# Kernel optimization log

Hardware: AMD Instinct MI355X
Metric: run time of the kernel (lower is better)

Reference implementation:

```python
"""One inference step of a hybrid prefix-context diffusion / flow-matching trunk (DEPTH layers).

Each layer (same weights for context and latent tokens):
  x += 1/2 * gate1 * SwiGLU_1(adaLN_1(x))                       (macaron half-step FFN)
  u  = adaLN_2(x);  [a_val,a_gate | B,C,h | q,k,v | g_a,g_b,g_c] = u @ W_in   (one combined projection)
     branch A: Conformer conv module  (GLU -> depthwise conv w31 -> LayerNorm -> swish -> pointwise to D)
     branch B: short gated conv       (B * dwconv_w3(C * h) -> pointwise to D)
     branch C: 2-D neighbourhood attention (QK-norm, learned 2-D relative bias) whose softmax also
               covers all context keys; context queries attend densely to context keys only
     m  = sig(g_a)*y_a + sig(g_b)*y_b + sig(g_c)*y_c ;  x += gate2 * (m @ W_merge)
  x += 1/2 * gate3 * SwiGLU_2(adaLN_3(x))
adaLN_i(x) = RMSNorm(x)*(1+scale_i)+shift_i with (shift,scale,gate) = SiLU(cond) @ W_ada + b_ada,
cond = c for latent tokens and the learned constant c_ctx for context tokens.

Inputs:
  x_prompt (BATCH, SEQ, D_MODEL)          context tokens of new requests (group i)
  x_sample (DEC_BATCH, DEC_SEQ, D_MODEL)  noisy latent tokens on a GRID_W-wide grid (group ii)
  cache_k, cache_v (DEC_BATCH, DEPTH, PAST_LEN, N_HEADS, HEAD_DIM)  cached context keys (QK-normed) / values
  c (DEC_BATCH, D_MODEL), c_ctx (D_MODEL,) and per-layer weights stacked along a leading DEPTH axis.
Outputs (tuple):
  y_prompt (BATCH, SEQ, D_MODEL), y_sample (DEC_BATCH, DEC_SEQ, D_MODEL),
  new_k (BATCH, DEPTH, SEQ, N_HEADS, HEAD_DIM), new_v (BATCH, DEPTH, SEQ, N_HEADS, HEAD_DIM)
"""
import jax, jax.numpy as jnp
from jax import lax
import numpy as np

D_MODEL = 1024
BATCH = 32
SEQ = 256
DEPTH = 2
DEC_BATCH = 8
DEC_SEQ = 4096
PAST_LEN = 512

GRID_W = 64
D_A = 512
CONV_A = 31
D_B = 512
CONV_B = 3
N_HEADS = 8
HEAD_DIM = 64
D_C = N_HEADS * HEAD_DIM
WIN_ROWS = 8
WIN_COLS = 16
Q_BLOCK_COLS = 16
K_BLOCK_COLS = 32
N_COL_BLOCKS = GRID_W // Q_BLOCK_COLS
D_FF = 2816
N_MOD = 9
N_IN = 2 * D_A + 3 * D_B + 3 * D_C + 3 * D_MODEL
CTX_Q_BLOCK = 128
EPS = 1e-6
NEG_INF = -1e30


def _rms(x, g):
    xf = x.astype(jnp.float32)
    y = xf * lax.rsqrt(jnp.mean(jnp.square(xf), axis=-1, keepdims=True) + EPS)
    return (y * g.astype(jnp.float32)).astype(x.dtype)


def _layer_norm(x, g, b):
    xf = x.astype(jnp.float32)
    mu = jnp.mean(xf, axis=-1, keepdims=True)
    xc = xf - mu
    y = xc * lax.rsqrt(jnp.mean(jnp.square(xc), axis=-1, keepdims=True) + EPS)
    return (y * g.astype(jnp.float32) + b.astype(jnp.float32)).astype(x.dtype)


def _swiglu(u, w_gate, w_up, w_down):
    return (jax.nn.silu(u @ w_gate) * (u @ w_up)) @ w_down


def _modulation(cvec, w_ada, b_ada):
    m = (jax.nn.silu(cvec) @ w_ada + b_ada).reshape(cvec.shape[0], N_MOD, D_MODEL)
    return [m[:, i][:, None, :] for i in range(N_MOD)]


def _dwconv(x, w, b=None):
    k = w.shape[0]
    y = lax.conv_general_dilated(
        x, w[:, None, :].astype(x.dtype), window_strides=(1,),
        padding=[(k // 2, k // 2)], dimension_numbers=('NWC', 'WIO', 'NWC'),
        feature_group_count=x.shape[-1])
    return y if b is None else y + b


def _project(u, w_in):
    sizes = [D_A, D_A, D_B, D_B, D_B, D_C, D_C, D_C, D_MODEL, D_MODEL]
    idx = [int(i) for i in np.cumsum(sizes)]
    return jnp.split(u @ w_in, idx, axis=-1)


def _heads(t):
    return t.reshape(*t.shape[:-1], N_HEADS, HEAD_DIM)


def _context_attention(q, k, v):
    b, t = q.shape[:2]
    scale = HEAD_DIM ** -0.5
    qb = q.reshape(b, t // CTX_Q_BLOCK, CTX_Q_BLOCK, N_HEADS, HEAD_DIM).transpose(1, 0, 2, 3, 4)

    def block(qi):
        s = jnp.einsum('bqhd,bkhd->bhqk', qi, k).astype(jnp.float32) * scale
        p = jax.nn.softmax(s, axis=-1).astype(v.dtype)
        return jnp.einsum('bhqk,bkhd->bqhd', p, v)

    o = lax.map(block, qb)
    return o.transpose(1, 0, 2, 3, 4).reshape(b, t, D_C)


def _neighbourhood_attention(q, k, v, k_ctx, v_ctx, rpb):
    b, t = q.shape[:2]
    rows = t // GRID_W
    kr = min(WIN_ROWS, rows)
    n_loc = kr * K_BLOCK_COLS
    scale = HEAD_DIM ** -0.5
    qg = q.reshape(b, rows, N_COL_BLOCKS, Q_BLOCK_COLS, N_HEADS, HEAD_DIM)
    kg = k.reshape(b, rows, GRID_W, N_HEADS, HEAD_DIM)
    vg = v.reshape(b, rows, GRID_W, N_HEADS, HEAD_DIM)
    q_cols = np.arange(GRID_W).reshape(N_COL_BLOCKS, Q_BLOCK_COLS)
    win_start = np.clip(q_cols - WIN_COLS // 2, 0, GRID_W - WIN_COLS)
    blk_start = np.clip(np.arange(N_COL_BLOCKS) * Q_BLOCK_COLS - WIN_COLS // 2, 0, GRID_W - K_BLOCK_COLS)
    k_cols = blk_start[:, None] + np.arange(K_BLOCK_COLS)
    kc = k_cols[:, None, :]
    col_valid = (kc >= win_start[..., None]) & (kc < win_start[..., None] + WIN_COLS)
    mask = jnp.asarray(np.broadcast_to(col_valid[:, :, None, :],
                                       (N_COL_BLOCKS, Q_BLOCK_COLS, kr, K_BLOCK_COLS))
                       .reshape(N_COL_BLOCKS, Q_BLOCK_COLS, n_loc))
    dc = np.clip(kc - q_cols[..., None], -(WIN_COLS - 1), WIN_COLS - 1) + WIN_COLS - 1
    col_bias = rpb[:, :, dc]

    def row(r):
        rs = jnp.clip(r - kr // 2, 0, rows - kr)
        k_rows = lax.dynamic_slice_in_dim(kg, rs, kr, axis=1)
        v_rows = lax.dynamic_slice_in_dim(vg, rs, kr, axis=1)
        k_loc = jnp.take(k_rows, k_cols, axis=2).transpose(0, 2, 1, 3, 4, 5).reshape(
            b, N_COL_BLOCKS, n_loc, N_HEADS, HEAD_DIM)
        v_loc = jnp.take(v_rows, k_cols, axis=2).transpose(0, 2, 1, 3, 4, 5).reshape(
            b, N_COL_BLOCKS, n_loc, N_HEADS, HEAD_DIM)
        dr = rs + jnp.arange(kr) - r + WIN_ROWS - 1
        bias = jnp.take(col_bias, dr, axis=1).transpose(0, 2, 3, 1, 4).reshape(
            N_HEADS, N_COL_BLOCKS, Q_BLOCK_COLS, n_loc)
        qr = lax.dynamic_index_in_dim(qg, r, axis=1, keepdims=False)
        s_loc = jnp.einsum('bjqhd,bjkhd->bhjqk', qr, k_loc).astype(jnp.float32) * scale \
            + bias.astype(jnp.float32)
        s_loc = jnp.where(mask, s_loc, NEG_INF)
        s_ctx = jnp.einsum('bjqhd,bphd->bhjqp', qr, k_ctx).astype(jnp.float32) * scale
        p = jax.nn.softmax(jnp.concatenate([s_loc, s_ctx], axis=-1), axis=-1).astype(v.dtype)
        o = jnp.einsum('bhjqk,bjkhd->bjqhd', p[..., :n_loc], v_loc) \
            + jnp.einsum('bhjqp,bphd->bjqhd', p[..., n_loc:], v_ctx)
        return o.reshape(b, GRID_W, N_HEADS, HEAD_DIM)

    o = lax.map(row, jnp.arange(rows))
    return o.transpose(1, 0, 2, 3, 4).reshape(b, t, D_C)


def _layer(x, mods, p, ctx_kv):
    sh1, sc1, g1, sh2, sc2, g2, sh3, sc3, g3 = mods
    u = _rms(x, p['g_ff1']) * (1 + sc1) + sh1
    x = x + 0.5 * g1 * _swiglu(u, p['w_ff1_gate'], p['w_ff1_up'], p['w_ff1_down'])

    u = _rms(x, p['g_mix']) * (1 + sc2) + sh2
    a_val, a_gate, b_g, c_g, h_b, q, k, v, ga, gb, gc = _project(u, p['w_in'])
    ha = _dwconv(a_val * jax.nn.sigmoid(a_gate), p['conv_a_w'], p['conv_a_b'])
    ya = jax.nn.silu(_layer_norm(ha, p['ln_a_g'], p['ln_a_b'])) @ p['w_a_out']
    yb = (b_g * _dwconv(c_g * h_b, p['conv_b_w'])) @ p['w_b_out']
    q = _rms(_heads(q), p['q_norm_g'])
    k = _rms(_heads(k), p['k_norm_g'])
    v = _heads(v)
    if ctx_kv is None:
        o = _context_attention(q, k, v)
        new_kv = (k, v)
    else:
        o = _neighbourhood_attention(q, k, v, ctx_kv[0], ctx_kv[1], p['rpb'])
        new_kv = None
    yc = o @ p['w_c_out']
    m = jax.nn.sigmoid(ga) * ya + jax.nn.sigmoid(gb) * yb + jax.nn.sigmoid(gc) * yc
    x = x + g2 * (m @ p['w_merge'])

    u = _rms(x, p['g_ff2']) * (1 + sc3) + sh3
    x = x + 0.5 * g3 * _swiglu(u, p['w_ff2_gate'], p['w_ff2_up'], p['w_ff2_down'])
    return x, new_kv


def setup_inputs(seed: int = 0) -> dict:
    key = jax.random.key(seed)
    ks = jax.random.split(key, 32)
    f32 = jnp.float32

    def nrm(k, shape, scale):
        return jax.random.normal(k, shape, f32) * scale

    L, D = DEPTH, D_MODEL
    return {
        "x_prompt": nrm(ks[0], (BATCH, SEQ, D), 1.0),
        "x_sample": nrm(ks[1], (DEC_BATCH, DEC_SEQ, D), 1.0),
        "cache_k": nrm(ks[2], (DEC_BATCH, DEPTH, PAST_LEN, N_HEADS, HEAD_DIM), 1.0),
        "cache_v": nrm(ks[3], (DEC_BATCH, DEPTH, PAST_LEN, N_HEADS, HEAD_DIM), 1.0),
        "c": nrm(ks[4], (DEC_BATCH, D), 1.0),
        "c_ctx": nrm(ks[5], (D,), 1.0),
        "w_ada": nrm(ks[6], (L, D, N_MOD * D), 0.5 * D ** -0.5),
        "b_ada": nrm(ks[7], (L, N_MOD * D), 0.02),
        "g_ff1": 1.0 + nrm(ks[8], (L, D), 0.02),
        "w_ff1_gate": nrm(ks[9], (L, D, D_FF), D ** -0.5),
        "w_ff1_up": nrm(ks[10], (L, D, D_FF), D ** -0.5),
        "w_ff1_down": nrm(ks[11], (L, D_FF, D), D_FF ** -0.5),
        "g_mix": 1.0 + nrm(ks[12], (L, D), 0.02),
        "w_in": nrm(ks[13], (L, D, N_IN), D ** -0.5),
        "conv_a_w": nrm(ks[14], (L, CONV_A, D_A), CONV_A ** -0.5),
        "conv_a_b": nrm(ks[15], (L, D_A), 0.02),
        "ln_a_g": 1.0 + nrm(ks[16], (L, D_A), 0.02),
        "ln_a_b": nrm(ks[17], (L, D_A), 0.02),
        "w_a_out": nrm(ks[18], (L, D_A, D), D_A ** -0.5),
        "conv_b_w": nrm(ks[19], (L, CONV_B, D_B), CONV_B ** -0.5),
        "w_b_out": nrm(ks[20], (L, D_B, D), D_B ** -0.5),
        "q_norm_g": 1.0 + nrm(ks[21], (L, HEAD_DIM), 0.02),
        "k_norm_g": 1.0 + nrm(ks[22], (L, HEAD_DIM), 0.02),
        "rpb": nrm(ks[23], (L, N_HEADS, 2 * WIN_ROWS - 1, 2 * WIN_COLS - 1), 0.1),
        "w_c_out": nrm(ks[24], (L, D_C, D), D_C ** -0.5),
        "w_merge": nrm(ks[25], (L, D, D), D ** -0.5),
        "g_ff2": 1.0 + nrm(ks[26], (L, D), 0.02),
        "w_ff2_gate": nrm(ks[27], (L, D, D_FF), D ** -0.5),
        "w_ff2_up": nrm(ks[28], (L, D, D_FF), D ** -0.5),
        "w_ff2_down": nrm(ks[29], (L, D_FF, D), D_FF ** -0.5),
    }


def reference(x_prompt, x_sample, cache_k, cache_v, c, c_ctx, w_ada, b_ada,
              g_ff1, w_ff1_gate, w_ff1_up, w_ff1_down, g_mix, w_in,
              conv_a_w, conv_a_b, ln_a_g, ln_a_b, w_a_out, conv_b_w, w_b_out,
              q_norm_g, k_norm_g, rpb, w_c_out, w_merge,
              g_ff2, w_ff2_gate, w_ff2_up, w_ff2_down):
    h_ctx = x_prompt
    h_lat = x_sample
    new_ks = []
    new_vs = []
    for l in range(DEPTH):
        p = {
            'g_ff1': g_ff1[l], 'w_ff1_gate': w_ff1_gate[l], 'w_ff1_up': w_ff1_up[l],
            'w_ff1_down': w_ff1_down[l], 'g_mix': g_mix[l], 'w_in': w_in[l],
            'conv_a_w': conv_a_w[l], 'conv_a_b': conv_a_b[l], 'ln_a_g': ln_a_g[l],
            'ln_a_b': ln_a_b[l], 'w_a_out': w_a_out[l], 'conv_b_w': conv_b_w[l],
            'w_b_out': w_b_out[l], 'q_norm_g': q_norm_g[l], 'k_norm_g': k_norm_g[l],
            'rpb': rpb[l], 'w_c_out': w_c_out[l], 'w_merge': w_merge[l],
            'g_ff2': g_ff2[l], 'w_ff2_gate': w_ff2_gate[l], 'w_ff2_up': w_ff2_up[l],
            'w_ff2_down': w_ff2_down[l],
        }
        mods_ctx = _modulation(c_ctx[None, :], w_ada[l], b_ada[l])
        mods_lat = _modulation(c, w_ada[l], b_ada[l])
        h_ctx, kv = _layer(h_ctx, mods_ctx, p, None)
        new_ks.append(kv[0])
        new_vs.append(kv[1])
        h_lat, _ = _layer(h_lat, mods_lat, p, (cache_k[:, l], cache_v[:, l]))
    new_k = jnp.stack(new_ks, axis=1)
    new_v = jnp.stack(new_vs, axis=1)
    return (h_ctx, h_lat, new_k, new_v)
```

## Files before the change

kernel.hip:

```cpp
#include <hip/hip_runtime.h>
#include <hip/hip_cooperative_groups.h>
#include <cstdio>
#include <cstdint>
namespace cg = cooperative_groups;

#define LAS __attribute__((address_space(3)))
typedef unsigned short bf16_t;
typedef short bf16x8 __attribute__((ext_vector_type(8)));
typedef short s16x4 __attribute__((ext_vector_type(4)));
typedef float f32x4 __attribute__((ext_vector_type(4)));
typedef unsigned u32x4 __attribute__((ext_vector_type(4)));
typedef unsigned u32x2 __attribute__((ext_vector_type(2)));

constexpr int DM = 1024, NCTX = 8192, NLAT = 32768, MTOK = NCTX + NLAT;
constexpr int DFF = 2816, NIN = 7168, NMODV = 9, MODW = 9 * 1024;
constexpr int NWAVES = 8, NTHR = 512;
constexpr float EPS = 1e-6f;

constexpr size_t MiB = 1u << 20;
constexpr size_t WS_MODS = 1 * MiB;
constexpr size_t WS_W = 2 * MiB;
constexpr size_t W_GU1 = WS_W, W_D1 = W_GU1 + 11 * MiB, W_IN = W_D1 + 11 * MiB / 2, W_B = W_IN + 14 * MiB, W_C = W_B + MiB, W_A = W_C + MiB,
                 W_M = W_A + MiB, W_GU2 = W_M + 2 * MiB, W_D2 = W_GU2 + 11 * MiB;
constexpr size_t WS_U = 54 * MiB, WS_H = 134 * MiB;
constexpr size_t WS_BG = 134 * MiB, WS_Q = 174 * MiB, WS_AOUT = 214 * MiB, WS_GLU = 254 * MiB, WS_CH = 294 * MiB, WS_K = 334 * MiB, WS_V = 374 * MiB;
constexpr size_t WS_GS = 254 * MiB;
constexpr size_t GS_STRIDE = 80 * MiB / 2, BR_STRIDE = 40 * MiB / 2, WO_STRIDE = MiB / 2;
constexpr size_t WS_CK = 494 * MiB, WS_CV = 502 * MiB, WS_END = 510 * MiB;
static_assert(W_D2 + 11 * MiB / 2 <= WS_U, "weights fit");
constexpr int LDS_BYTES = 147456;
constexpr int FOLD_ROW0 = 128 * 256;
constexpr size_t WS_PART = 414 * MiB;

__device__ __forceinline__ unsigned f2bf(float f) { unsigned u = __builtin_bit_cast(unsigned, f); return (u + 0x7fffu + ((u >> 16) & 1u)) >> 16; }
__device__ __forceinline__ unsigned pk2(float lo, float hi) { return f2bf(lo) | (f2bf(hi) << 16); }
typedef float f32x2_t __attribute__((ext_vector_type(2))); typedef __bf16 bf16x2_t __attribute__((ext_vector_type(2)));
__device__ __forceinline__ unsigned cvt_pk_bf16(float lo, float hi) { f32x2_t v = {lo, hi}; bf16x2_t b = __builtin_convertvector(v, bf16x2_t); return __builtin_bit_cast(unsigned, b); }
__device__ __forceinline__ float bflo(unsigned w) { return __uint_as_float(w << 16); }
__device__ __forceinline__ float bfhi(unsigned w) { return __uint_as_float(w & 0xffff0000u); }
__device__ __forceinline__ float sigmoidf_(float x) { return __builtin_amdgcn_rcpf(1.f + __expf(-x)); }
__device__ __forceinline__ float siluf_(float x) { return x * sigmoidf_(x); }
__device__ __forceinline__ float wave_sum(float v) {
#pragma unroll
    for (int o = 1; o < 64; o <<= 1) v += __shfl_xor(v, o);
    return v;
}
__device__ __forceinline__ int opaque_zero() { int z; asm volatile("s_mov_b32 %0, 0" : "=s"(z)); return z; }
__device__ __forceinline__ int opaque_vzero() { int z; asm volatile("v_mov_b32 %0, 0" : "=v"(z)); return z; }
template <class T> __device__ __forceinline__ T* launder_ptr(T* p) { T* r; asm volatile("s_mov_b64 %0, %1" : "=s"(r) : "s"(p)); return r; }
#define LDS_WAIT() asm volatile("s_waitcnt lgkmcnt(0)" ::: "memory")

namespace pg8 {
#define PG8_LAS __attribute__((address_space(3)))
constexpr int BM = 256, BK = 64, HALF = 128, HTB = HALF * BK * 2, STAGE_BYTES = 8 * HTB, NXCD = 8, WGM = 8;
__device__ __forceinline__ int lds_byte(int r, int c) { const int st = (r >> 4) * 2 + (c >> 5), rr = r & 15, cc = c & 31, ob = rr * 64 + cc * 2; return st * 1024 + (ob ^ (((ob >> 9) & 1) << 5)); }
__device__ __forceinline__ void stage_rc(int b, int& R, int& C) { const int st = b / 1024, sb = b % 1024, swz = sb ^ (((sb >> 9) & 1) << 5); R = (st >> 1) * 16 + swz / 64; C = (st & 1) * 32 + (swz % 64) / 2; }
__device__ __forceinline__ int perm32(int rho) { const int n = rho >> 4, i = rho & 15; return 8 * (i >> 2) + 4 * n + (i & 3); }

struct Unit { int pm, pn, seg, kb, nkt, part, slot; };
struct Gemm { const bf16_t* A; const bf16_t* Bt; size_t segA, segB; int M, N, K; };

struct Order {
    int nM, nN, nwg, G, c, nseg, nt, split, nMf;
    __device__ void init(int M, int N, int K, int G_, int c_, int nseg_, int split_) { nM = M / BM; nN = N / BM; nwg = nM * nN; G = G_; c = c_; nseg = nseg_; nt = K / BK;
        split = (split_ && nseg_ == 1 && (nwg % G_) * 2 == G_ && (nt % 4) == 0 && G_ % 16 == 0 && ((G_ / 2) % nN) == 0) ? 1 : 0; nMf = split ? nM - (G_ / 2) / nN : nM; }
    __device__ bool next(int i, Unit& u) const {
        const int tile = i / nseg, seg = i - tile * nseg;
        u.seg = seg; u.kb = 0; u.nkt = nt; u.part = 0; u.slot = 0;
        const int nwf = nMf * nN;
        if (split && tile == nwf / G) { const int pair = (c >> 4) * 8 + (c & 7), half = (c >> 3) & 1;
            u.pm = nMf + pair / nN; u.pn = pair % nN; u.kb = half * (nt >> 1); u.nkt = nt >> 1; u.part = 1 + half; u.slot = pair; return true; }
        const long L = (long)tile * G + c; if (L >= nwf) return false;
        int wgid = (int)L; { const int q = nwf / NXCD, r = nwf % NXCD, xcd = wgid % NXCD, off = wgid / NXCD; wgid = (xcd < r ? xcd * (q + 1) : r * (q + 1) + (xcd - r) * q) + off; }
        const int nig = WGM * nN, gid = wgid / nig, fm = gid * WGM, gsz = (nMf - fm) < WGM ? (nMf - fm) : WGM;
        u.pm = fm + ((wgid % nig) % gsz); u.pn = (wgid % nig) / gsz; return true;
    }
};

template <class Epi, bool ALIGN_EPI, bool SP2>
__device__ __forceinline__ void gemm_phase(PG8_LAS unsigned char* lds, const Gemm g, const Order& S, const Epi& E) {
    const int tid = threadIdx.x + opaque_vzero(), wid = __builtin_amdgcn_readfirstlane(tid >> 6), lane = tid & 63, wr = wid >> 2, wc = wid & 3, fr = lane & 15, fq = lane >> 4;
    const int K = g.K;
    unsigned voffA[2], voffB[2];
#pragma unroll
    for (int i = 0; i < 2; ++i) { int R, C; stage_rc(tid * 16 + i * 8192, R, C); const int Rb = Epi::PERM ? ((R & ~31) + perm32(R & 31)) : R;
        voffA[i] = (unsigned)(R * K + C) * 2u; voffB[i] = (unsigned)(Rb * K + C) * 2u; }
    const size_t kstep = (size_t)(BK * 2);
    const size_t hstep = (size_t)HALF * K * 2;
    const size_t tstep = 2 * hstep;
    const unsigned ldsw = (unsigned)wid * 1024u;
    const int aoff = lds_byte(wr * 64 + fr, fq * 8), boff = lds_byte(wc * 32 + fr, fq * 8);
#define PG8_SA(b, h) (((b) * 2 + (h)) * HTB)
#define PG8_SB(b, h) ((4 + (b) * 2 + (h)) * HTB)
#define PG8_STAGE(bufoff, gbase, voff) do { _Pragma("unroll") for (int _i = 0; _i < 2; ++_i) \
        __builtin_amdgcn_global_load_lds((const unsigned*)((const char*)(gbase) + (voff)[_i]), (PG8_LAS unsigned*)(lds + (bufoff) + ldsw + _i * 8192), 16, 0, 0); } while (0)
#define PG8_LDA(dst, b, h) do { _Pragma("unroll") for (int m = 0; m < 4; ++m) _Pragma("unroll") for (int k = 0; k < 2; ++k) dst[m][k] = *(const PG8_LAS bf16x8*)(lds + PG8_SA(b, h) + aoff + m * 2048 + k * 1024); } while (0)
#define PG8_LDB(dst, b, h) do { _Pragma("unroll") for (int n = 0; n < 2; ++n) _Pragma("unroll") for (int k = 0; k < 2; ++k) dst[n][k] = *(const PG8_LAS bf16x8*)(lds + PG8_SB(b, h) + boff + n * 2048 + k * 1024); } while (0)
#define PG8_MMA(ai, bj, At, Bt) do { __builtin_amdgcn_s_setprio(1); _Pragma("unroll") for (int m = 0; m < 4; ++m) _Pragma("unroll") for (int n = 0; n < 2; ++n) _Pragma("unroll") for (int k = 0; k < 2; ++k) \
        acc[ai][bj][m][n] = __builtin_amdgcn_mfma_f32_16x16x32_bf16(Bt[n][k], At[m][k], acc[ai][bj][m][n], 0, 0, 0); __builtin_amdgcn_s_setprio(0); } while (0)
#define PG8_WAIT_V(n) asm volatile("s_waitcnt vmcnt(" #n ")" ::: "memory")
#define PG8_WAIT_L(n) asm volatile("s_waitcnt lgkmcnt(" #n ")" ::: "memory")
#define PG8_BAR __builtin_amdgcn_s_barrier()
#define PG8_SCHED __builtin_amdgcn_sched_barrier(0)
    Unit cur, nxt; int ui = 0;
    if (!S.next(0, cur)) return;
    f32x4 acc[2][2][4][2];
#pragma unroll
    for (int a = 0; a < 2; ++a)
#pragma unroll
        for (int b = 0; b < 2; ++b)
#pragma unroll
            for (int m = 0; m < 4; ++m)
#pragma unroll
                for (int n = 0; n < 2; ++n) acc[a][b][m][n] = (f32x4){0.f, 0.f, 0.f, 0.f};
    bf16x8 At[4][2], B0[2][2], B1[2][2];
    const char* cA = (const char*)(g.A + cur.seg * g.segA) + (size_t)cur.pm * tstep + (size_t)cur.kb * kstep; const char* cB = (const char*)(g.Bt + cur.seg * g.segB) + (size_t)cur.pn * tstep + (size_t)cur.kb * kstep;
    if constexpr (SP2) {
        PG8_STAGE(PG8_SB(0, 0), cB, voffB); PG8_STAGE(PG8_SB(0, 1), cB + hstep, voffB); PG8_STAGE(PG8_SA(0, 0), cA, voffA); PG8_STAGE(PG8_SA(0, 1), cA + hstep, voffA);
        if (wr == 1) PG8_BAR;
        PG8_WAIT_V(2); PG8_BAR;
        PG8_STAGE(PG8_SB(1, 0), cB + kstep, voffB); PG8_STAGE(PG8_SA(1, 0), cA + kstep, voffA); PG8_STAGE(PG8_SB(1, 1), cB + hstep + kstep, voffB);
        PG8_WAIT_V(6); PG8_BAR;
    } else {
        PG8_STAGE(PG8_SB(0, 0), cB, voffB); PG8_STAGE(PG8_SA(0, 0), cA, voffA); PG8_STAGE(PG8_SB(0, 1), cB + hstep, voffB); PG8_STAGE(PG8_SA(0, 1), cA + hstep, voffA);
        if (wr == 1) PG8_BAR;
        PG8_WAIT_V(4); PG8_BAR;
        PG8_STAGE(PG8_SB(1, 0), cB + kstep, voffB); PG8_STAGE(PG8_SA(1, 0), cA + kstep, voffA); PG8_STAGE(PG8_SB(1, 1), cB + hstep + kstep, voffB);
        PG8_WAIT_V(6); PG8_BAR;
    }
    for (;;) {
        const bool has_next = S.next(ui + 1, nxt);
        const char* nA = has_next ? (const char*)(g.A + nxt.seg * g.segA) + (size_t)nxt.pm * tstep + (size_t)nxt.kb * kstep : cA; const char* nB = has_next ? (const char*)(g.Bt + nxt.seg * g.segB) + (size_t)nxt.pn * tstep + (size_t)nxt.kb * kstep : cB;
        const int nt = cur.nkt;
        for (int t = 0; t < nt; t += 2) {
            const bool last = (t == nt - 2);
            const char* a1 = cA + (size_t)(t + 1) * kstep;
            const char* a2 = last ? nA : cA + (size_t)(t + 2) * kstep; const char* b2 = last ? nB : cB + (size_t)(t + 2) * kstep;
            const char* a3 = a2 + kstep; const char* b3 = b2 + kstep;
            if constexpr (SP2) {
            PG8_LDB(B0, 0, 0); PG8_LDB(B1, 0, 1); PG8_SCHED; PG8_LDA(At, 0, 0); PG8_STAGE(PG8_SA(1, 1), a1 + hstep, voffA);
            PG8_WAIT_V(8); PG8_WAIT_L(0); PG8_BAR; PG8_MMA(0, 0, At, B0); PG8_MMA(0, 1, At, B1); PG8_BAR; PG8_SCHED;
            PG8_LDA(At, 0, 1); PG8_STAGE(PG8_SB(0, 0), b2, voffB); PG8_STAGE(PG8_SB(0, 1), b2 + hstep, voffB); PG8_STAGE(PG8_SA(0, 0), a2, voffA);
            PG8_WAIT_V(8); PG8_WAIT_L(0); PG8_BAR; PG8_MMA(1, 0, At, B0); PG8_MMA(1, 1, At, B1); PG8_BAR; PG8_SCHED;
            PG8_LDB(B0, 1, 0); PG8_LDB(B1, 1, 1); PG8_SCHED; PG8_LDA(At, 1, 0); PG8_STAGE(PG8_SA(0, 1), a2 + hstep, voffA);
            PG8_WAIT_V(8); PG8_WAIT_L(0); PG8_BAR; PG8_MMA(0, 0, At, B0); PG8_MMA(0, 1, At, B1); PG8_BAR; PG8_SCHED;
            PG8_LDA(At, 1, 1); PG8_STAGE(PG8_SB(1, 0), b3, voffB); PG8_STAGE(PG8_SB(1, 1), b3 + hstep, voffB); PG8_STAGE(PG8_SA(1, 0), a3, voffA);
            PG8_WAIT_V(8); PG8_WAIT_L(0); PG8_BAR; PG8_MMA(1, 0, At, B0); PG8_MMA(1, 1, At, B1); PG8_BAR; PG8_SCHED;
            } else {
            PG8_LDB(B0, 0, 0); PG8_SCHED; PG8_LDA(At, 0, 0); PG8_STAGE(PG8_SA(1, 1), a1 + hstep, voffA);
            PG8_WAIT_L(8); PG8_BAR; PG8_WAIT_L(0); PG8_MMA(0, 0, At, B0); PG8_BAR; PG8_SCHED;
            PG8_LDB(B1, 0, 1); PG8_STAGE(PG8_SB(0, 0), b2, voffB);
            PG8_BAR; PG8_WAIT_L(0); PG8_MMA(0, 1, At, B1); PG8_BAR;
            PG8_LDA(At, 0, 1); PG8_STAGE(PG8_SA(0, 0), a2, voffA);
            PG8_BAR; PG8_WAIT_L(0); PG8_MMA(1, 0, At, B0); PG8_BAR; PG8_SCHED;
            PG8_STAGE(PG8_SB(0, 1), b2 + hstep, voffB);
            PG8_WAIT_V(6); PG8_BAR; PG8_MMA(1, 1, At, B1); PG8_BAR;
            PG8_LDB(B0, 1, 0); PG8_SCHED; PG8_LDA(At, 1, 0); PG8_STAGE(PG8_SA(0, 1), a2 + hstep, voffA);
            PG8_WAIT_L(8); PG8_BAR; PG8_WAIT_L(0); PG8_MMA(0, 0, At, B0); PG8_BAR; PG8_SCHED;
            PG8_LDB(B1, 1, 1); PG8_STAGE(PG8_SB(1, 0), b3, voffB);
            PG8_BAR; PG8_WAIT_L(0); PG8_MMA(0, 1, At, B1); PG8_BAR;
            PG8_LDA(At, 1, 1); PG8_STAGE(PG8_SA(1, 0), a3, voffA);
            PG8_BAR; PG8_WAIT_L(0); PG8_MMA(1, 0, At, B0); PG8_BAR; PG8_SCHED;
            PG8_STAGE(PG8_SB(1, 1), b3 + hstep, voffB);
            PG8_WAIT_V(6); PG8_BAR; PG8_MMA(1, 1, At, B1); PG8_BAR;
            }
        }
        if constexpr (ALIGN_EPI) { if (wr == 0) PG8_BAR; }
        E(acc, cur, wr, wc, fr, fq);
        if (!has_next) break;
#pragma unroll
        for (int a = 0; a < 2; ++a)
#pragma unroll
            for (int b = 0; b < 2; ++b)
#pragma unroll
                for (int m = 0; m < 4; ++m)
#pragma unroll
                    for (int n = 0; n < 2; ++n) acc[a][b][m][n] = (f32x4){0.f, 0.f, 0.f, 0.f};
        cur = nxt; cA = nA; cB = nB; ++ui;
        if constexpr (ALIGN_EPI) { if (wr == 1) PG8_BAR; }
    }
    PG8_WAIT_V(0);
    if constexpr (!ALIGN_EPI) { if (wr == 0) PG8_BAR; }
    PG8_BAR;
#undef PG8_SA
#undef PG8_SB
#undef PG8_STAGE
#undef PG8_LDA
#undef PG8_LDB
#undef PG8_MMA
#undef PG8_WAIT_V
#undef PG8_WAIT_L
#undef PG8_BAR
#undef PG8_SCHED
}

typedef f32x4 Acc[2][2][4][2];

__device__ __forceinline__ u32x4 pack8(const f32x4 a, const f32x4 b) {
    u32x4 w; w.x = cvt_pk_bf16(a[0], a[1]); w.y = cvt_pk_bf16(a[2], a[3]); w.z = cvt_pk_bf16(b[0], b[1]); w.w = cvt_pk_bf16(b[2], b[3]); return w;
}

struct EpiSwiGLU {
    static constexpr bool PERM = true;
    bf16_t* H;
    __device__ __forceinline__ void operator()(const Acc& acc, const Unit& u, int wr, int wc, int fr, int fq) const {
        const int row0 = u.pm * BM + wr * 64 + fr, col0 = u.pn * HALF + wc * 32 + 8 * fq;
#pragma unroll
        for (int ai = 0; ai < 2; ++ai)
#pragma unroll
            for (int m = 0; m < 4; ++m) {
                bf16_t* rowp = H + (size_t)(row0 + ai * HALF + m * 16) * DFF + col0;
                f32x4 h0, h1;
#pragma unroll
                for (int j = 0; j < 4; ++j) { h0[j] = siluf_(acc[ai][0][m][0][j]) * acc[ai][1][m][0][j]; h1[j] = siluf_(acc[ai][0][m][1][j]) * acc[ai][1][m][1][j]; }
                *(u32x4*)rowp = pack8(h0, h1);
                __builtin_amdgcn_sched_barrier(0);
            }
    }
};

struct EpiResid {
    static constexpr bool PERM = false;
    float* out; const float* gate; long long pdelta; int half;
    __device__ __forceinline__ void operator()(const Acc& acc, const Unit& u, int wr, int wc, int fr, int fq) const {
        const int v = u.pm < 32 ? 0 : 1 + ((u.pm - 32) >> 4);
        const float* gv = gate + (size_t)v * MODW;
        const int col0 = u.pn * BM + wc * 32 + 4 * fq;
        f32x4 g[2][2];
#pragma unroll
        for (int bj = 0; bj < 2; ++bj)
#pragma unroll
            for (int n = 0; n < 2; ++n) g[bj][n] = *(const f32x4*)(gv + col0 + bj * HALF + n * 16) * (half ? 0.5f : 1.0f);
        const bool p2 = u.part == 2;
        const long long boff = p2 ? pdelta + 4ll * ((long long)u.slot * (BM * BM) + wc * 32 + 4 * fq)
                                  : 4ll * ((long long)u.pm * BM * DM + col0);
        const int pitch = p2 ? BM : DM;
        float* base = (float*)((char*)out + boff);
#pragma unroll
        for (int ai = 0; ai < 2; ++ai)
#pragma unroll
            for (int m = 0; m < 4; ++m) {
                float* pr = base + (size_t)(ai * HALF + wr * 64 + m * 16 + fr) * pitch;
#pragma unroll
                for (int bj = 0; bj < 2; ++bj)
#pragma unroll
                    for (int n = 0; n < 2; ++n) {
                        f32x4 x = *(const f32x4*)(pr + bj * HALF + n * 16);
                        if (p2) x = (f32x4){0.f, 0.f, 0.f, 0.f};
                        *(f32x4*)(pr + bj * HALF + n * 16) = x + g[bj][n] * acc[ai][bj][m][n];
                    }
                __builtin_amdgcn_sched_barrier(0);
            }
    }
};

struct EpiWin {
    static constexpr bool PERM = true;
    bf16_t *GLU, *CH, *BG, *Q, *Kb, *Vb; const float *qg, *kg; float *newk, *newv; int layer;
    __device__ __forceinline__ void operator()(const Acc& acc, const Unit& u, int wr, int wc, int fr, int fq) const {
        const int row0 = u.pm * BM + wr * 64 + fr, cw = wc * 32 + 8 * fq, pn = u.pn;
        if (pn < 8) {
            bf16_t* O = (pn < 4 ? GLU : CH); const int col0 = (pn & 3) * HALF + cw;
#pragma unroll
            for (int ai = 0; ai < 2; ++ai)
#pragma unroll
                for (int m = 0; m < 4; ++m) {
                    f32x4 h0, h1;
                    if (pn < 4) {
#pragma unroll
                        for (int j = 0; j < 4; ++j) { h0[j] = acc[ai][0][m][0][j] * sigmoidf_(acc[ai][1][m][0][j]); h1[j] = acc[ai][0][m][1][j] * sigmoidf_(acc[ai][1][m][1][j]); }
                    } else { h0 = acc[ai][0][m][0] * acc[ai][1][m][0]; h1 = acc[ai][0][m][1] * acc[ai][1][m][1]; }
                    *(u32x4*)(O + (size_t)(row0 + ai * HALF + m * 16) * 512 + col0) = pack8(h0, h1);
                    __builtin_amdgcn_sched_barrier(0);
                }
        } else if (pn < 10 || pn >= 14) {
            bf16_t* O = (pn < 10 ? BG : Vb); const int colt = (pn < 10 ? pn - 8 : pn - 14) * BM + cw;
            const bool wnew = (pn >= 14) && (u.pm < 32);
#pragma unroll
            for (int ai = 0; ai < 2; ++ai)
#pragma unroll
                for (int m = 0; m < 4; ++m) {
                    const int row = row0 + ai * HALF + m * 16;
#pragma unroll
                    for (int bj = 0; bj < 2; ++bj) {
                        *(u32x4*)(O + (size_t)row * 512 + colt + bj * HALF) = pack8(acc[ai][bj][m][0], acc[ai][bj][m][1]);
                        if (wnew) { float* p = newv + ((size_t)(u.pm * 2 + layer) * 256 + (row - u.pm * BM)) * 512 + colt + bj * HALF;
                            *(f32x4*)p = acc[ai][bj][m][0]; *(f32x4*)(p + 4) = acc[ai][bj][m][1]; }
                    }
                    __builtin_amdgcn_sched_barrier(0);
                }
        } else {
            const bool isk = pn >= 12; bf16_t* O = isk ? Kb : Q; const float* gn = isk ? kg : qg;
            const int head = 4 * ((pn - 10) & 1) + wc; const bool wnew = isk && (u.pm < 32);
            f32x4 gv[2][2];
#pragma unroll
            for (int bj = 0; bj < 2; ++bj)
#pragma unroll
                for (int n = 0; n < 2; ++n) gv[bj][n] = *(const f32x4*)(gn + 32 * bj + 8 * fq + 4 * n);
#pragma unroll
            for (int ai = 0; ai < 2; ++ai)
#pragma unroll
                for (int m = 0; m < 4; ++m) {
                    const int row = row0 + ai * HALF + m * 16;
                    float ss = 0.f;
#pragma unroll
                    for (int bj = 0; bj < 2; ++bj)
#pragma unroll
                        for (int n = 0; n < 2; ++n) { const f32x4 x = acc[ai][bj][m][n]; ss += (x[0] * x[0] + x[1] * x[1]) + (x[2] * x[2] + x[3] * x[3]); }
                    ss += __shfl_xor(ss, 16); ss += __shfl_xor(ss, 32);
                    const float rinv = __builtin_amdgcn_rsqf(ss * (1.f / 64.f) + EPS);
#pragma unroll
                    for (int bj = 0; bj < 2; ++bj) {
                        const f32x4 y0 = acc[ai][bj][m][0] * rinv * gv[bj][0], y1 = acc[ai][bj][m][1] * rinv * gv[bj][1];
                        const int col = head * 64 + 32 * bj + 8 * fq;
                        *(u32x4*)(O + (size_t)row * 512 + col) = pack8(y0, y1);
                        if (wnew) { float* p = newk + ((size_t)(u.pm * 2 + layer) * 256 + (row - u.pm * BM)) * 512 + col; *(f32x4*)p = y0; *(f32x4*)(p + 4) = y1; }
                    }
                    __builtin_amdgcn_sched_barrier(0);
                }
        }
    }
};

struct EpiGates {
    static constexpr bool PERM = true;
    bf16_t* GS;
    __device__ __forceinline__ void operator()(const Acc& acc, const Unit& u, int wr, int wc, int fr, int fq) const {
        const int gi = u.pn >> 2; const int bi = gi == 0 ? 2 : gi - 1; bf16_t* O = GS + (size_t)bi * GS_STRIDE;
        const int row0 = u.pm * BM + wr * 64 + fr, col0 = (u.pn & 3) * BM + wc * 32 + 8 * fq;
#pragma unroll
        for (int ai = 0; ai < 2; ++ai)
#pragma unroll
            for (int m = 0; m < 4; ++m)
#pragma unroll
                for (int bj = 0; bj < 2; ++bj) {
                    f32x4 h0, h1;
#pragma unroll
                    for (int j = 0; j < 4; ++j) { h0[j] = sigmoidf_(acc[ai][bj][m][0][j]); h1[j] = sigmoidf_(acc[ai][bj][m][1][j]); }
                    *(u32x4*)(O + (size_t)(row0 + ai * HALF + m * 16) * DM + col0 + bj * HALF) = pack8(h0, h1);
                    __builtin_amdgcn_sched_barrier(0);
                }
    }
};

struct EpiM {
    static constexpr bool PERM = true;
    const bf16_t* GS; bf16_t* Mo;
    __device__ __forceinline__ void operator()(const Acc& acc, const Unit& u, int wr, int wc, int fr, int fq) const {
        const bf16_t* Gs = GS + (size_t)u.seg * GS_STRIDE;
        const int row0 = u.pm * BM + wr * 64 + fr, col0 = u.pn * BM + wc * 32 + 8 * fq;
#pragma unroll
        for (int ai = 0; ai < 2; ++ai)
#pragma unroll
            for (int m = 0; m < 4; ++m)
#pragma unroll
                for (int bj = 0; bj < 2; ++bj) {
                    const size_t off = (size_t)(row0 + ai * HALF + m * 16) * DM + col0 + bj * HALF;
                    const u32x4 gw = *(const u32x4*)(Gs + off);
                    f32x4 h0, h1;
                    h0[0] = bflo(gw.x) * acc[ai][bj][m][0][0]; h0[1] = bfhi(gw.x) * acc[ai][bj][m][0][1]; h0[2] = bflo(gw.y) * acc[ai][bj][m][0][2]; h0[3] = bfhi(gw.y) * acc[ai][bj][m][0][3];
                    h1[0] = bflo(gw.z) * acc[ai][bj][m][1][0]; h1[1] = bfhi(gw.z) * acc[ai][bj][m][1][1]; h1[2] = bflo(gw.w) * acc[ai][bj][m][1][2]; h1[3] = bfhi(gw.w) * acc[ai][bj][m][1][3];
                    if (u.seg != 0) { const u32x4 mw = *(const u32x4*)(Mo + off);
                        h0[0] += bflo(mw.x); h0[1] += bfhi(mw.x); h0[2] += bflo(mw.y); h0[3] += bfhi(mw.y);
                        h1[0] += bflo(mw.z); h1[1] += bfhi(mw.z); h1[2] += bflo(mw.w); h1[3] += bfhi(mw.w); }
                    *(u32x4*)(Mo + off) = pack8(h0, h1);
                    __builtin_amdgcn_sched_barrier(0);
                }
    }
};
}

struct Args { const float* in[32]; };
__device__ __forceinline__ const float* inp(const Args& a, int i) { return a.in[i + opaque_zero()]; }

__device__ __forceinline__ void cvt_block(const float* W, int N, int K, int k0, int n0, bf16_t* WT, int dst_row0, float* scr, int lane) {
#pragma unroll 8
    for (int i = 0; i < 32; ++i) { const int kk = 2 * i + (lane >> 5); scr[kk * 33 + (lane & 31)] = W[(size_t)(k0 + kk) * N + n0 + (lane & 31)]; }
    LDS_WAIT();
    const int c = lane & 7;
#pragma unroll
    for (int j = 0; j < 4; ++j) { const int n = (lane >> 3) + 8 * j; const float* s = scr + (8 * c) * 33 + n;
        u32x4 o; o.x = pk2(s[0 * 33], s[1 * 33]); o.y = pk2(s[2 * 33], s[3 * 33]); o.z = pk2(s[4 * 33], s[5 * 33]); o.w = pk2(s[6 * 33], s[7 * 33]);
        *(u32x4*)(WT + (size_t)(dst_row0 + n) * K + k0 + 8 * c) = o; }
    LDS_WAIT();
}
__device__ __forceinline__ int win_dst(int n) {
    if (n < 512) return 256 * (n >> 7) + (n & 127);
    if (n < 1024) { const int s = n - 512; return 256 * (s >> 7) + 128 + (s & 127); }
    if (n < 1536) return 2048 + (n - 1024);
    if (n < 2048) { const int s = n - 1536; return 1024 + 256 * (s >> 7) + (s & 127); }
    if (n < 2560) { const int s = n - 2048; return 1024 + 256 * (s >> 7) + 128 + (s & 127); }
    if (n < 3584) { const int base = n < 3072 ? 2560 : 3072; const int s = n - base, head = s >> 6, dim = s & 63;
        return base + 256 * (head >> 2) + 128 * (dim >> 5) + 32 * (head & 3) + (dim & 31); }
    return n;
}
__device__ __forceinline__ void convert_weights(const Args& a, int l, unsigned char* lds, int gw, int ngw, int wave, int lane) {
    float* scr = (float*)(lds + wave * 8448);
    unsigned char* ws = (unsigned char*)inp(a, 31);
    constexpr int I_GU = 16 * 88, I_D = 44 * 32, I_IN = 16 * 224, I_O = 8 * 32, I_M = 16 * 32;
    constexpr int NIT = 6 * I_GU + I_IN + 3 * I_O + I_M;
    static_assert(I_GU == I_D, "");
    for (int it = gw; it < NIT; it += ngw) {
        int r = it;
        if (r < 6 * I_GU) {
            const int which = r / I_GU; r -= which * I_GU;
            const int ff = which / 3, kind = which % 3;
            if (kind < 2) {
                const float* W = inp(a, (ff ? 27 : 9) + kind) + (size_t)l * DM * DFF;
                const int kb = r / 88, nb = r % 88, n0 = nb * 32;
                cvt_block(W, DFF, DM, kb * 64, n0, (bf16_t*)(ws + (ff ? W_GU2 : W_GU1)), 256 * (n0 >> 7) + 128 * kind + (n0 & 127), scr, lane);
            } else {
                const float* W = inp(a, ff ? 29 : 11) + (size_t)l * DFF * DM;
                const int kb = r / 32, nb = r % 32;
                cvt_block(W, DM, DFF, kb * 64, nb * 32, (bf16_t*)(ws + (ff ? W_D2 : W_D1)), nb * 32, scr, lane);
            }
            continue;
        }
        r -= 6 * I_GU;
        if (r < I_IN) { const int kb = r / 224, nb = r % 224; cvt_block(inp(a, 13) + (size_t)l * DM * NIN, NIN, DM, kb * 64, nb * 32, (bf16_t*)(ws + W_IN), win_dst(nb * 32), scr, lane); continue; }
        r -= I_IN;
        if (r < 3 * I_O) { const int which = r / I_O; r -= which * I_O; const int kb = r / 32, nb = r % 32;
            const float* W = inp(a, which == 0 ? 18 : (which == 1 ? 20 : 24)) + (size_t)l * 512 * DM;
            cvt_block(W, DM, 512, kb * 64, nb * 32, (bf16_t*)(ws + (which == 0 ? W_A : (which == 1 ? W_B : W_C))), nb * 32, scr, lane); continue; }
        r -= 3 * I_O;
        { const int kb = r / 32, nb = r % 32; cvt_block(inp(a, 25) + (size_t)l * DM * DM, DM, DM, kb * 64, nb * 32, (bf16_t*)(ws + W_M), nb * 32, scr, lane); }
    }
}

__device__ __forceinline__ void compute_mods(const Args& a, unsigned char* lds, int tid, int wave, int lane) {
    float* sT = (float*)lds;
    float* red = (float*)(lds + 49152);
    const float* c = inp(a, 4); const float* cctx = inp(a, 5);
    for (int k = tid; k < DM; k += NTHR) {
        sT[k * 12 + 0] = siluf_(cctx[k]);
#pragma unroll
        for (int v = 1; v < 9; ++v) sT[k * 12 + v] = siluf_(c[(v - 1) * DM + k]);
        sT[k * 12 + 9] = 0.f; sT[k * 12 + 10] = 0.f; sT[k * 12 + 11] = 0.f;
    }
    __syncthreads();
    float* mods = (float*)((unsigned char*)inp(a, 31) + WS_MODS);
    for (int unit = blockIdx.x; unit < 288; unit += gridDim.x) {
        const int l = unit / 144, cb = unit % 144, col = cb * 64 + lane;
        const float* W = inp(a, 6) + (size_t)l * DM * MODW + col;
        float acc[9];
#pragma unroll
        for (int v = 0; v < 9; ++v) acc[v] = 0.f;
#pragma unroll 8
        for (int kk = 0; kk < 128; ++kk) {
            const int k = wave * 128 + kk;
            const float w = W[(size_t)k * MODW];
            const f32x4 s0 = *(const f32x4*)(sT + k * 12), s1 = *(const f32x4*)(sT + k * 12 + 4), s2 = *(const f32x4*)(sT + k * 12 + 8);
            acc[0] += s0[0] * w; acc[1] += s0[1] * w; acc[2] += s0[2] * w; acc[3] += s0[3] * w;
            acc[4] += s1[0] * w; acc[5] += s1[1] * w; acc[6] += s1[2] * w; acc[7] += s1[3] * w; acc[8] += s2[0] * w;
        }
#pragma unroll
        for (int v = 0; v < 9; ++v) red[(wave * 9 + v) * 64 + lane] = acc[v];
        __syncthreads();
        for (int idx = tid; idx < 576; idx += NTHR) {
            const int v = idx >> 6, ln = idx & 63; float s = inp(a, 7)[(size_t)l * MODW + cb * 64 + ln];
#pragma unroll
            for (int w = 0; w < 8; ++w) s += red[(w * 9 + v) * 64 + ln];
            mods[((size_t)l * 9 + v) * MODW + cb * 64 + ln] = s;
        }
        __syncthreads();
    }
}

__device__ __forceinline__ void adaln_phase(const float* in0, const float* in1, const float* g, const float* modl, int ish, bf16_t* U, float* xcopy, const float* fold, int gw, int ngw, int lane) {
    for (int row = gw; row < MTOK; row += ngw) {
        const float* xr = (row < NCTX ? in0 : in1) + (size_t)row * DM;
        const int v = row < NCTX ? 0 : 1 + ((row - NCTX) >> 12);
        const float* sh = modl + (size_t)v * MODW + ish * DM; const float* sc = sh + DM;
        f32x4 x[4]; float ss = 0.f;
#pragma unroll
        for (int j = 0; j < 4; ++j) { x[j] = *(const f32x4*)(xr + 256 * j + 4 * lane);
            if (fold && row >= FOLD_ROW0) x[j] += *(const f32x4*)(fold + ((size_t)(((row - FOLD_ROW0) >> 8) * 4 + j) * 256 + (row & 255)) * 256 + 4 * lane);
            if (xcopy && (!fold || row >= FOLD_ROW0)) *(f32x4*)(xcopy + (size_t)row * DM + 256 * j + 4 * lane) = x[j]; ss += (x[j][0] * x[j][0] + x[j][1] * x[j][1]) + (x[j][2] * x[j][2] + x[j][3] * x[j][3]); }
        const float rinv = __builtin_amdgcn_rsqf(wave_sum(ss) * (1.f / DM) + EPS);
#pragma unroll
        for (int j = 0; j < 4; ++j) {
            const int c = 256 * j + 4 * lane;
            const f32x4 gg = *(const f32x4*)(g + c), s1 = *(const f32x4*)(sc + c), s0 = *(const f32x4*)(sh + c);
            const f32x4 y = x[j] * rinv * gg * (s1 + 1.f) + s0;
            u32x2 w; w.x = pk2(y[0], y[1]); w.y = pk2(y[2], y[3]);
            *(u32x2*)(U + (size_t)row * DM + c) = w;
        }
    }
}

namespace att {
constexpr int PITCH = 272, KS_OFF = 0, VS_OFF = 64 * PITCH, RPB_OFF = 2 * 64 * PITCH;
typedef short v4i16_t __attribute__((ext_vector_type(4)));
__device__ __forceinline__ s16x4 vtr(const LAS char* p) { return __builtin_bit_cast(s16x4, __builtin_amdgcn_ds_read_tr16_b64_v4i16((LAS v4i16_t*)p)); }

struct TileSrc { const bf16_t* k; const bf16_t* v; };

template <bool LOCAL>
__device__ __forceinline__ void tile_compute(const LAS char* ldsb, const bf16x8 (&qf)[2], f32x4 (&O)[4], float& mrun, float& lrun,
                                             int hl, int koff, int fr, int fq, int lane, const float* rpbrow, const int (&dci)[8], unsigned vmask) {
    constexpr int NMT = LOCAL ? 2 : 4;
    f32x4 s[NMT];
#pragma unroll
    for (int mt = 0; mt < NMT; ++mt) {
        s[mt] = (f32x4){0.f, 0.f, 0.f, 0.f};
#pragma unroll
        for (int ks = 0; ks < 2; ++ks) {
            const bf16x8 kf = *(const LAS bf16x8*)(ldsb + KS_OFF + (koff + 16 * mt + fr) * PITCH + hl * 128 + ks * 64 + fq * 16);
            s[mt] = __builtin_amdgcn_mfma_f32_16x16x32_bf16(kf, qf[ks], s[mt], 0, 0, 0);
        }
    }
    float tmax = -1e30f;
#pragma unroll
    for (int mt = 0; mt < NMT; ++mt)
#pragma unroll
        for (int j = 0; j < 4; ++j) {
            float v = s[mt][j] * 0.125f;
            if (LOCAL) { v += rpbrow[dci[mt * 4 + j]]; if (!((vmask >> (mt * 4 + j)) & 1u)) v = -1e30f; }
            s[mt][j] = v; tmax = fmaxf(tmax, v);
        }
    tmax = fmaxf(tmax, __shfl_xor(tmax, 16)); tmax = fmaxf(tmax, __shfl_xor(tmax, 32));
    const float mnew = fmaxf(mrun, tmax), alpha = __expf(mrun - mnew);
    float psum = 0.f;
#pragma unroll
    for (int mt = 0; mt < NMT; ++mt)
#pragma unroll
        for (int j = 0; j < 4; ++j) { const float p = __expf(s[mt][j] - mnew); s[mt][j] = p; psum += p; }
    lrun = lrun * alpha + psum; mrun = mnew;
#pragma unroll
    for (int dt = 0; dt < 4; ++dt) O[dt] = O[dt] * alpha;
    const int g = lane >> 4, q = (lane & 15) >> 2, p4 = lane & 3;
#pragma unroll
    for (int kk = 0; kk < NMT / 2; ++kk) {
        bf16x8 pb;
        { const u32x4 w = pg8::pack8(s[2 * kk], s[2 * kk + 1]); pb = __builtin_bit_cast(bf16x8, w); }
#pragma unroll
        for (int dt = 0; dt < 4; ++dt) {
            const LAS char* vb = ldsb + VS_OFF + hl * 128 + 32 * dt + 8 * p4;
            const s16x4 v0 = vtr(vb + (koff + 32 * kk + 4 * g + q) * PITCH);
            const s16x4 v1 = vtr(vb + (koff + 32 * kk + 16 + 4 * g + q) * PITCH);
            bf16x8 vf; vf[0] = v0[0]; vf[1] = v0[1]; vf[2] = v0[2]; vf[3] = v0[3]; vf[4] = v1[0]; vf[5] = v1[1]; vf[6] = v1[2]; vf[7] = v1[3];
            O[dt] = __builtin_amdgcn_mfma_f32_16x16x32_bf16(vf, pb, O[dt], 0, 0, 0);
        }
    }
}

template <bool LATENT>
__device__ __forceinline__ void unit(unsigned char* lds, bf16_t* QO, const bf16_t* Kb, const bf16_t* Vb, const bf16_t* CK, const bf16_t* CV, const float* rpb_l,
                                     int qrow0  , int keyrow0  , int hp, int r  ,
                                     int tid, int wave, int lane) {
    const LAS char* ldsb = (const LAS char*)(LAS unsigned char*)lds;
    const int hl = wave >> 2, J = wave & 3, fr = lane & 15, fq = lane >> 4;
    const int rs = LATENT ? min(max(r - 4, 0), 56) : 0;
    constexpr int NT = LATENT ? 16 : 4;
    int dci[8]; unsigned vmask = 0u; int koff = 0;
    if (LATENT) {
        const int qc = 16 * J + fr, wstart = min(max(qc - 8, 0), 48);
        koff = min(max(16 * J - 8, 0), 32);
#pragma unroll
        for (int mt = 0; mt < 2; ++mt)
#pragma unroll
            for (int j = 0; j < 4; ++j) { const int kc = koff + 16 * mt + 4 * fq + j;
                dci[mt * 4 + j] = min(max(kc - qc, -15), 15) + 15;
                if (kc >= wstart && kc < wstart + 16) vmask |= 1u << (mt * 4 + j); }
        float* tb = (float*)(lds + RPB_OFF);
        for (int i = tid; i < 2 * 15 * 32; i += NTHR) { const int h2 = i / 480, rem = i % 480, dr = rem >> 5, dc = rem & 31;
            tb[i] = dc < 31 ? rpb_l[((2 * hp + h2) * 15 + dr) * 31 + dc] : 0.f; }
    } else {
#pragma unroll
        for (int i = 0; i < 8; ++i) dci[i] = 0;
    }
    bf16x8 qf[2];
    { const bf16_t* qp = QO + (size_t)(qrow0 + 16 * J + fr) * 512 + (2 * hp + hl) * 64 + 8 * fq;
      qf[0] = *(const bf16x8*)qp; qf[1] = *(const bf16x8*)(qp + 32); }
    f32x4 O[4];
#pragma unroll
    for (int dt = 0; dt < 4; ++dt) O[dt] = (f32x4){0.f, 0.f, 0.f, 0.f};
    float mrun = -1e30f, lrun = 0.f;
    const int key0 = tid >> 4, part = tid & 15;
    u32x4 kreg[2], vreg[2];
    auto tsrc = [&](int t) -> TileSrc {
        TileSrc s;
        if (LATENT) {
            if (t < 8) { s.k = CK + (size_t)(t * 64) * 512 + hp * 128; s.v = CV + (size_t)(t * 64) * 512 + hp * 128; }
            else { const size_t ro = (size_t)(keyrow0 + (rs + t - 8) * 64) * 512 + hp * 128; s.k = Kb + ro; s.v = Vb + ro; }
        } else { const size_t ro = (size_t)(keyrow0 + t * 64) * 512 + hp * 128; s.k = Kb + ro; s.v = Vb + ro; }
        return s;
    };
    { const TileSrc s0 = tsrc(0);
#pragma unroll
      for (int i = 0; i < 2; ++i) { const size_t o = (size_t)(key0 + 32 * i) * 512 + part * 8; kreg[i] = *(const u32x4*)(s0.k + o); vreg[i] = *(const u32x4*)(s0.v + o); } }
    for (int t = 0; t < NT; ++t) {
        __syncthreads();
#pragma unroll
        for (int i = 0; i < 2; ++i) { const int lo = (key0 + 32 * i) * PITCH + part * 16;
            *(u32x4*)(lds + KS_OFF + lo) = kreg[i]; *(u32x4*)(lds + VS_OFF + lo) = vreg[i]; }
        __syncthreads();
        if (t + 1 < NT) { const TileSrc s1 = tsrc(t + 1);
#pragma unroll
            for (int i = 0; i < 2; ++i) { const size_t o = (size_t)(key0 + 32 * i) * 512 + part * 8; kreg[i] = *(const u32x4*)(s1.k + o); vreg[i] = *(const u32x4*)(s1.v + o); } }
        if (LATENT && t >= 8) {
            const int dr = (rs + t - 8) - r + 7;
            const float* rpbrow = (const float*)(lds + RPB_OFF) + (hl * 15 + dr) * 32;
            tile_compute<true>(ldsb, qf, O, mrun, lrun, hl, koff, fr, fq, lane, rpbrow, dci, vmask);
        } else {
            tile_compute<false>(ldsb, qf, O, mrun, lrun, hl, 0, fr, fq, lane, nullptr, dci, 0u);
        }
    }
    lrun += __shfl_xor(lrun, 16); lrun += __shfl_xor(lrun, 32);
    const float linv = 1.f / lrun;
    bf16_t* op = QO + (size_t)(qrow0 + 16 * J + fr) * 512 + (2 * hp + hl) * 64 + 4 * fq;
#pragma unroll
    for (int dt = 0; dt < 4; ++dt) { u32x2 w; w.x = cvt_pk_bf16(O[dt][0] * linv, O[dt][1] * linv); w.y = cvt_pk_bf16(O[dt][2] * linv, O[dt][3] * linv); *(u32x2*)(op + 16 * dt) = w; }
    __syncthreads();
}
}

__device__ __forceinline__ void conva_unit(unsigned char* lds, const bf16_t* GLU, bf16_t* AOUT, const float* cw, const float* cb, const float* lg, const float* lb,
                                           int rowbase, int len, int t0, int tid, int wave, int lane) {
    bf16_t* in_s = (bf16_t*)lds;
    float* hs = (float*)(lds + 62 * 512 * 2);
    for (int idx = tid; idx < 62 * 64; idx += NTHR) {
        const int i = idx >> 6, ch = idx & 63, p = t0 - 15 + i;
        u32x4 v = (u32x4){0u, 0u, 0u, 0u};
        if (p >= 0 && p < len) v = *(const u32x4*)(GLU + (size_t)(rowbase + p) * 512 + ch * 8);
        *(u32x4*)(in_s + i * 512 + ch * 8) = v;
    }
    float w[31];
#pragma unroll
    for (int j = 0; j < 31; ++j) w[j] = cw[j * 512 + tid];
    const float bias = cb[tid];
    __syncthreads();
    float col[62];
#pragma unroll
    for (int i = 0; i < 62; ++i) col[i] = __uint_as_float((unsigned)in_s[i * 512 + tid] << 16);
#pragma unroll
    for (int tt = 0; tt < 32; ++tt) {
        float acc = bias;
#pragma unroll
        for (int j = 0; j < 31; ++j) acc += col[tt + j] * w[j];
        hs[tt * 512 + tid] = acc;
    }
    __syncthreads();
#pragma unroll
    for (int q = 0; q < 4; ++q) {
        const int tt = wave * 4 + q;
        const f32x4 a = *(const f32x4*)(hs + tt * 512 + lane * 8), b = *(const f32x4*)(hs + tt * 512 + lane * 8 + 4);
        const float mean = wave_sum((a[0] + a[1]) + (a[2] + a[3]) + (b[0] + b[1]) + (b[2] + b[3])) * (1.f / 512.f);
        const f32x4 da = a - mean, db = b - mean;
        const float var = wave_sum((da[0] * da[0] + da[1] * da[1]) + (da[2] * da[2] + da[3] * da[3]) + (db[0] * db[0] + db[1] * db[1]) + (db[2] * db[2] + db[3] * db[3])) * (1.f / 512.f);
        const float rstd = __builtin_amdgcn_rsqf(var + EPS);
        const f32x4 g0 = *(const f32x4*)(lg + lane * 8), g1 = *(const f32x4*)(lg + lane * 8 + 4), b0 = *(const f32x4*)(lb + lane * 8), b1 = *(const f32x4*)(lb + lane * 8 + 4);
        f32x4 y0 = da * rstd * g0 + b0, y1 = db * rstd * g1 + b1;
#pragma unroll
        for (int j = 0; j < 4; ++j) { y0[j] = siluf_(y0[j]); y1[j] = siluf_(y1[j]); }
        *(u32x4*)(AOUT + (size_t)(rowbase + t0 + tt) * 512 + lane * 8) = pg8::pack8(y0, y1);
    }
    __syncthreads();
}

__device__ __forceinline__ void convb_phase(bf16_t* BG, const bf16_t* CH, const float* w3, int gtid, int nthreads) {
    for (int idx = gtid; idx < MTOK * 64; idx += nthreads) {
        const int row = idx >> 6, ch = idx & 63;
        int pos, len; if (row < NCTX) { pos = row & 255; len = 256; } else { pos = (row - NCTX) & 4095; len = 4096; }
        const u32x4 z = (u32x4){0u, 0u, 0u, 0u};
        const u32x4 c1 = *(const u32x4*)(CH + (size_t)row * 512 + ch * 8);
        const u32x4 c0 = pos > 0 ? *(const u32x4*)(CH + (size_t)(row - 1) * 512 + ch * 8) : z;
        const u32x4 c2 = pos < len - 1 ? *(const u32x4*)(CH + (size_t)(row + 1) * 512 + ch * 8) : z;
        const u32x4 bg = *(const u32x4*)(BG + (size_t)row * 512 + ch * 8);
        f32x4 wa[3], wb[3];
#pragma unroll
        for (int j = 0; j < 3; ++j) { wa[j] = *(const f32x4*)(w3 + j * 512 + ch * 8); wb[j] = *(const f32x4*)(w3 + j * 512 + ch * 8 + 4); }
        f32x4 y0, y1;
#define CB_(o, k, W, c0w, c1w, c2w, bgw, F) o[k] = F(bgw) * (F(c0w) * W[0][k] + F(c1w) * W[1][k] + F(c2w) * W[2][k])
        CB_(y0, 0, wa, c0.x, c1.x, c2.x, bg.x, bflo); CB_(y0, 1, wa, c0.x, c1.x, c2.x, bg.x, bfhi);
        CB_(y0, 2, wa, c0.y, c1.y, c2.y, bg.y, bflo); CB_(y0, 3, wa, c0.y, c1.y, c2.y, bg.y, bfhi);
        CB_(y1, 0, wb, c0.z, c1.z, c2.z, bg.z, bflo); CB_(y1, 1, wb, c0.z, c1.z, c2.z, bg.z, bfhi);
        CB_(y1, 2, wb, c0.w, c1.w, c2.w, bg.w, bflo); CB_(y1, 3, wb, c0.w, c1.w, c2.w, bg.w, bfhi);
#undef CB_
        *(u32x4*)(BG + (size_t)row * 512 + ch * 8) = pg8::pack8(y0, y1);
    }
}

#ifndef PHASE_MASK
#define PHASE_MASK 0xFFFFF
#endif
#define PH_ON(n) ((PHASE_MASK >> (n)) & 1)
#ifndef LAST_PHASE
#define LAST_PHASE 99
#endif
#define PHX(n) if (l * 12 + (n) <= LAST_PHASE)

__global__ void __launch_bounds__(NTHR, 2) fwd_megakernel(Args a) {
    extern __shared__ __attribute__((aligned(16))) unsigned char lds[];
    cg::grid_group grid = cg::this_grid();
    const int G = gridDim.x, bx = blockIdx.x;
    PG8_LAS unsigned char* ldsg = (PG8_LAS unsigned char*)lds;
    unsigned bar_epoch = 0;
    grid.sync();
#define GSYNC() do { asm volatile("s_waitcnt vmcnt(0) lgkmcnt(0)" ::: "memory"); __syncthreads(); ++bar_epoch; \
        if (threadIdx.x == 0) { unsigned* ctr_ = (unsigned*)inp(a, 31); \
            __builtin_amdgcn_fence(__ATOMIC_RELEASE, "agent"); asm volatile("s_waitcnt vmcnt(0)" ::: "memory"); \
            __hip_atomic_fetch_add(ctr_, 1u, __ATOMIC_RELAXED, __HIP_MEMORY_SCOPE_AGENT); \
            const unsigned want_ = bar_epoch * gridDim.x; unsigned spins_ = 0; \
            while (__hip_atomic_load(ctr_, __ATOMIC_RELAXED, __HIP_MEMORY_SCOPE_AGENT) < want_ && ++spins_ < (1u << 24)) __builtin_amdgcn_s_sleep(2); \
            __builtin_amdgcn_fence(__ATOMIC_ACQUIRE, "agent"); asm volatile("s_waitcnt vmcnt(0)" ::: "memory"); } \
        __syncthreads(); } while (0)
#define TIDS const int tid = threadIdx.x + opaque_vzero(), lane = tid & 63, wave = __builtin_amdgcn_readfirstlane(tid >> 6); \
             const int gw = bx * NWAVES + wave, ngw = G * NWAVES, gtid = bx * NTHR + tid, nthreads = G * NTHR; (void)gw; (void)ngw; (void)gtid; (void)nthreads; (void)lane;
#define BASES const int z_ = opaque_zero(); unsigned char* ws = (unsigned char*)inp(a, 31); float* out = (float*)inp(a, 30); const int lp = l + z_; const int bxp = bx + z_, Gp = G + z_; (void)bxp; (void)Gp; \
              const float* modl = (const float*)(ws + WS_MODS) + (size_t)lp * 9 * MODW; (void)modl; (void)out;

    {
        TIDS
#if PH_ON(0)
        compute_mods(a, lds, tid, wave, lane);
#endif
        unsigned char* ws = (unsigned char*)inp(a, 31);
        bf16_t* CK = (bf16_t*)(ws + WS_CK); bf16_t* CV = (bf16_t*)(ws + WS_CV);
        for (int i = gtid; i < 2 * 524288; i += nthreads) {
            const int which = i >= 524288; const int j = which ? i - 524288 : i;
            const float* src = inp(a, which ? 3 : 2) + (size_t)j * 8; bf16_t* dst = (which ? CV : CK) + (size_t)j * 8;
            const f32x4 x0 = *(const f32x4*)src, x1 = *(const f32x4*)(src + 4);
            u32x4 w; w.x = pk2(x0[0], x0[1]); w.y = pk2(x0[2], x0[3]); w.z = pk2(x1[0], x1[1]); w.w = pk2(x1[2], x1[3]);
            *(u32x4*)dst = w;
        }
    }
    GSYNC();

    for (int l = 0; l < 2; ++l) {
        PHX(1) {
            TIDS BASES
#if PH_ON(1)
            convert_weights(a, lp, lds, gw, ngw, wave, lane);
#endif
#if PH_ON(2)
            const float* xin0 = lp == 0 ? inp(a, 0) : out;
            const float* xin1 = lp == 0 ? inp(a, 1) - (size_t)NCTX * DM : out;
            adaln_phase(xin0, xin1, inp(a, 8) + lp * DM, modl, 0, (bf16_t*)(ws + WS_U), out, lp == 0 ? nullptr : (const float*)(ws + WS_PART), gw, ngw, lane);
#endif
        }
        GSYNC();
#if PH_ON(3)
        PHX(2) { BASES
          pg8::Gemm g{(const bf16_t*)(ws + WS_U), (const bf16_t*)(ws + W_GU1), 0, 0, MTOK, 2 * DFF, DM}; pg8::Order S; S.init(MTOK, 2 * DFF, DM, Gp, bxp, 1, 0);
          pg8::EpiSwiGLU E{(bf16_t*)(ws + WS_H)}; pg8::gemm_phase<pg8::EpiSwiGLU, true, true>(ldsg, g, S, E); }
#endif
        GSYNC();
#if PH_ON(4)
        PHX(3) { BASES
          pg8::Gemm g{(const bf16_t*)(ws + WS_H), (const bf16_t*)(ws + W_D1), 0, 0, MTOK, DM, DFF}; pg8::Order S; S.init(MTOK, DM, DFF, Gp, bxp, 1, 1);
          pg8::EpiResid E{out, modl + 2 * DM, (long long)((unsigned long long)(ws + WS_PART) - (unsigned long long)out), 1}; pg8::gemm_phase<pg8::EpiResid, true, true>(ldsg, g, S, E); }
#endif
        GSYNC();
#if PH_ON(14)
        PHX(4) { TIDS BASES
          adaln_phase(out, out, inp(a, 12) + lp * DM, modl, 3, (bf16_t*)(ws + WS_U), out, (const float*)(ws + WS_PART), gw, ngw, lane); }
#endif
        GSYNC();
#if PH_ON(5)
        PHX(5) { BASES
          float* newk = out + (size_t)MTOK * DM; float* newv = newk + (size_t)32 * 2 * 256 * 512;
          pg8::Gemm g{(const bf16_t*)(ws + WS_U), (const bf16_t*)(ws + W_IN), 0, 0, MTOK, 4096, DM}; pg8::Order S; S.init(MTOK, 4096, DM, Gp, bxp, 1, 0);
          pg8::EpiWin E{(bf16_t*)(ws + WS_GLU), (bf16_t*)(ws + WS_CH), (bf16_t*)(ws + WS_BG), (bf16_t*)(ws + WS_Q), (bf16_t*)(ws + WS_K), (bf16_t*)(ws + WS_V),
                        inp(a, 21) + lp * 64, inp(a, 22) + lp * 64, newk, newv, lp};
          pg8::gemm_phase<pg8::EpiWin, true, true>(ldsg, g, S, E); }
#endif
        GSYNC();
        PHX(6) {
            TIDS BASES
            bf16_t* Q = (bf16_t*)(ws + WS_Q); const bf16_t* Kb = (const bf16_t*)(ws + WS_K); const bf16_t* Vb = (const bf16_t*)(ws + WS_V);
#if PH_ON(11)
            {
            const bf16_t* CK = (const bf16_t*)(ws + WS_CK); const bf16_t* CV = (const bf16_t*)(ws + WS_CV);
            const float* rpb_l = inp(a, 23) + (size_t)lp * 8 * 15 * 31;
            for (int u = bxp; u < 2048; u += Gp) {
                const int b = u >> 8, hp = (u >> 6) & 3, r = u & 63;
                const size_t co = (size_t)((b * 2 + lp) * 512) * 512;
                att::unit<true>(lds, Q, Kb, Vb, CK + co, CV + co, rpb_l, NCTX + b * 4096 + r * 64, NCTX + b * 4096, hp, r, tid, wave, lane);
            }
            for (int u = bxp; u < 512; u += Gp) {
                const int b = u >> 4, hp = (u >> 2) & 3, qb = u & 3;
                att::unit<false>(lds, Q, Kb, Vb, nullptr, nullptr, nullptr, b * 256 + qb * 64, b * 256, hp, 0, tid, wave, lane);
            }
            }
#endif
#if PH_ON(12)
            {
            const float* cw = inp(a, 14) + (size_t)lp * 31 * 512; const float* cb = inp(a, 15) + lp * 512; const float* lg = inp(a, 16) + lp * 512; const float* lb = inp(a, 17) + lp * 512;
            for (int u = bxp; u < 1280; u += Gp) {
                int rowbase, len, t0;
                if (u < 256) { rowbase = (u >> 3) * 256; len = 256; t0 = (u & 7) * 32; }
                else { const int v = u - 256; rowbase = NCTX + (v >> 7) * 4096; len = 4096; t0 = (v & 127) * 32; }
                conva_unit(lds, (const bf16_t*)(ws + WS_GLU), (bf16_t*)(ws + WS_AOUT), cw, cb, lg, lb, rowbase, len, t0, tid, wave, lane);
            }
            }
#endif
#if PH_ON(13)
            convb_phase((bf16_t*)(ws + WS_BG), (const bf16_t*)(ws + WS_CH), inp(a, 19) + (size_t)lp * 3 * 512, gtid, nthreads);
#endif
        }
        GSYNC();
#if PH_ON(6)
        PHX(7) { BASES
          const bf16_t* Wg = (const bf16_t*)(ws + W_IN) + (size_t)4096 * DM;
          pg8::Gemm g{(const bf16_t*)(ws + WS_U), Wg, 0, 0, MTOK, 3072, DM}; pg8::Order S; S.init(MTOK, 3072, DM, Gp, bxp, 1, 0);
          pg8::EpiGates E{(bf16_t*)(ws + WS_GS)}; pg8::gemm_phase<pg8::EpiGates, true, true>(ldsg, g, S, E); }
#endif
        GSYNC();
#if PH_ON(7)
        PHX(8) { BASES
          pg8::Gemm g{(const bf16_t*)(ws + WS_BG), (const bf16_t*)(ws + W_B), BR_STRIDE, WO_STRIDE, MTOK, DM, 512}; pg8::Order S; S.init(MTOK, DM, 512, Gp, bxp, 3, 0);
          pg8::EpiM E{(const bf16_t*)(ws + WS_GS), (bf16_t*)(ws + WS_U)}; pg8::gemm_phase<pg8::EpiM, true, true>(ldsg, g, S, E); }
#endif
        GSYNC();
#if PH_ON(8)
        PHX(9) { BASES
          pg8::Gemm g{(const bf16_t*)(ws + WS_U), (const bf16_t*)(ws + W_M), 0, 0, MTOK, DM, DM}; pg8::Order S; S.init(MTOK, DM, DM, Gp, bxp, 1, 1);
          pg8::EpiResid E{out, modl + 5 * DM, (long long)((unsigned long long)(ws + WS_PART) - (unsigned long long)out), 0}; pg8::gemm_phase<pg8::EpiResid, true, true>(ldsg, g, S, E); }
#endif
        GSYNC();
#if PH_ON(14)
        PHX(10) { TIDS BASES
          adaln_phase(out, out, inp(a, 26) + lp * DM, modl, 6, (bf16_t*)(ws + WS_U), out, (const float*)(ws + WS_PART), gw, ngw, lane); }
#endif
        GSYNC();
#if PH_ON(9)
        PHX(11) { BASES
          pg8::Gemm g{(const bf16_t*)(ws + WS_U), (const bf16_t*)(ws + W_GU2), 0, 0, MTOK, 2 * DFF, DM}; pg8::Order S; S.init(MTOK, 2 * DFF, DM, Gp, bxp, 1, 0);
          pg8::EpiSwiGLU E{(bf16_t*)(ws + WS_H)}; pg8::gemm_phase<pg8::EpiSwiGLU, true, true>(ldsg, g, S, E); }
#endif
        GSYNC();
#if PH_ON(10)
        PHX(12) { BASES
          pg8::Gemm g{(const bf16_t*)(ws + WS_H), (const bf16_t*)(ws + W_D2), 0, 0, MTOK, DM, DFF}; pg8::Order S; S.init(MTOK, DM, DFF, Gp, bxp, 1, 1);
          pg8::EpiResid E{out, modl + 8 * DM, (long long)((unsigned long long)(ws + WS_PART) - (unsigned long long)out), 1}; pg8::gemm_phase<pg8::EpiResid, true, true>(ldsg, g, S, E); }
#endif
        GSYNC();
    }
    { const int l = 1; TIDS BASES
      const float* fold = (const float*)(ws + WS_PART);
      for (int idx = gtid; idx < (MTOK - FOLD_ROW0) * 256; idx += nthreads) {
          const int row = FOLD_ROW0 + (idx >> 8), c4 = idx & 255, j = c4 >> 6, ln = c4 & 63;
          float* o = out + (size_t)row * DM + 256 * j + 4 * ln;
          *(f32x4*)o = *(const f32x4*)o + *(const f32x4*)(fold + ((size_t)(((row - FOLD_ROW0) >> 8) * 4 + j) * 256 + (row & 255)) * 256 + 4 * ln);
      } }
}

extern "C" void kernel_launch(void* const* d_in, const int* in_sizes, int n_in, void* d_out, int out_size, void* d_ws, size_t ws_size, hipStream_t stream) {
    static int grid = 0;
    if (grid == 0) {
        if (n_in != 30 || ws_size < WS_END) { fprintf(stderr, "kernel_launch: unexpected inputs (n_in %d, ws %zu)\n", n_in, ws_size); grid = -1; return; }
        int dev = 0, cus = 0, per_cu = 0;
        hipGetDevice(&dev);
        hipDeviceGetAttribute(&cus, hipDeviceAttributeMultiprocessorCount, dev);
        hipFuncSetAttribute((const void*)fwd_megakernel, hipFuncAttributeMaxDynamicSharedMemorySize, LDS_BYTES);
        hipOccupancyMaxActiveBlocksPerMultiprocessor(&per_cu, (const void*)fwd_megakernel, NTHR, LDS_BYTES);
        if (per_cu < 1) per_cu = 1;
        (void)hipGetLastError();
        grid = cus;
        if (grid > 256) grid = 256;
    }
    if (grid < 0) return;
    Args a{};
    for (int i = 0; i < 30; ++i) a.in[i] = (const float*)d_in[i];
    a.in[30] = (const float*)d_out; a.in[31] = (const float*)d_ws;
    (void)hipMemsetAsync(d_ws, 0, 256, stream);
    void* args[] = {&a};
    hipError_t e = hipLaunchCooperativeKernel((const void*)fwd_megakernel, dim3(grid), dim3(NTHR), args, LDS_BYTES, stream);
    if (e != hipSuccess) fprintf(stderr, "cooperative launch failed: %s (grid %d)\n", hipGetErrorString(e), grid);
}
```

Baseline: 6.100 ms.

## Drop split-K tail balancing, batch epilogue loads, and widen attention key tiles

```diff
diff --git a/kernel.hip b/kernel.hip
--- a/kernel.hip
+++ b/kernel.hip
@@ -29,8 +29,6 @@
 constexpr size_t WS_CK = 494 * MiB, WS_CV = 502 * MiB, WS_END = 510 * MiB;
 static_assert(W_D2 + 11 * MiB / 2 <= WS_U, "weights fit");
 constexpr int LDS_BYTES = 147456;
-constexpr int FOLD_ROW0 = 128 * 256;
-constexpr size_t WS_PART = 414 * MiB;
 
 __device__ __forceinline__ unsigned f2bf(float f) { unsigned u = __builtin_bit_cast(unsigned, f); return (u + 0x7fffu + ((u >> 16) & 1u)) >> 16; }
 __device__ __forceinline__ unsigned pk2(float lo, float hi) { return f2bf(lo) | (f2bf(hi) << 16); }
@@ -57,30 +55,25 @@
 __device__ __forceinline__ void stage_rc(int b, int& R, int& C) { const int st = b / 1024, sb = b % 1024, swz = sb ^ (((sb >> 9) & 1) << 5); R = (st >> 1) * 16 + swz / 64; C = (st & 1) * 32 + (swz % 64) / 2; }
 __device__ __forceinline__ int perm32(int rho) { const int n = rho >> 4, i = rho & 15; return 8 * (i >> 2) + 4 * n + (i & 3); }
 
-struct Unit { int pm, pn, seg, kb, nkt, part, slot; };
+struct Unit { int pm, pn, seg; };
 struct Gemm { const bf16_t* A; const bf16_t* Bt; size_t segA, segB; int M, N, K; };
 
 struct Order {
-    int nM, nN, nwg, G, c, nseg, nt, split, nMf;
-    __device__ void init(int M, int N, int K, int G_, int c_, int nseg_, int split_) { nM = M / BM; nN = N / BM; nwg = nM * nN; G = G_; c = c_; nseg = nseg_; nt = K / BK;
-        split = (split_ && nseg_ == 1 && (nwg % G_) * 2 == G_ && (nt % 4) == 0 && G_ % 16 == 0 && ((G_ / 2) % nN) == 0) ? 1 : 0; nMf = split ? nM - (G_ / 2) / nN : nM; }
+    int nM, nN, nwg, G, c, nseg;
+    __device__ void init(int M, int N, int G_, int c_, int nseg_) { nM = M / BM; nN = N / BM; nwg = nM * nN; G = G_; c = c_; nseg = nseg_; }
     __device__ bool next(int i, Unit& u) const {
         const int tile = i / nseg, seg = i - tile * nseg;
-        u.seg = seg; u.kb = 0; u.nkt = nt; u.part = 0; u.slot = 0;
-        const int nwf = nMf * nN;
-        if (split && tile == nwf / G) { const int pair = (c >> 4) * 8 + (c & 7), half = (c >> 3) & 1;
-            u.pm = nMf + pair / nN; u.pn = pair % nN; u.kb = half * (nt >> 1); u.nkt = nt >> 1; u.part = 1 + half; u.slot = pair; return true; }
-        const long L = (long)tile * G + c; if (L >= nwf) return false;
-        int wgid = (int)L; { const int q = nwf / NXCD, r = nwf % NXCD, xcd = wgid % NXCD, off = wgid / NXCD; wgid = (xcd < r ? xcd * (q + 1) : r * (q + 1) + (xcd - r) * q) + off; }
-        const int nig = WGM * nN, gid = wgid / nig, fm = gid * WGM, gsz = (nMf - fm) < WGM ? (nMf - fm) : WGM;
-        u.pm = fm + ((wgid % nig) % gsz); u.pn = (wgid % nig) / gsz; return true;
+        const long L = (long)tile * G + c; if (L >= nwg) return false;
+        int wgid = (int)L; { const int q = nwg / NXCD, r = nwg % NXCD, xcd = wgid % NXCD, off = wgid / NXCD; wgid = (xcd < r ? xcd * (q + 1) : r * (q + 1) + (xcd - r) * q) + off; }
+        const int nig = WGM * nN, gid = wgid / nig, fm = gid * WGM, gsz = (nM - fm) < WGM ? (nM - fm) : WGM;
+        u.pm = fm + ((wgid % nig) % gsz); u.pn = (wgid % nig) / gsz; u.seg = seg; return true;
     }
 };
 
 template <class Epi, bool ALIGN_EPI, bool SP2>
 __device__ __forceinline__ void gemm_phase(PG8_LAS unsigned char* lds, const Gemm g, const Order& S, const Epi& E) {
     const int tid = threadIdx.x + opaque_vzero(), wid = __builtin_amdgcn_readfirstlane(tid >> 6), lane = tid & 63, wr = wid >> 2, wc = wid & 3, fr = lane & 15, fq = lane >> 4;
-    const int K = g.K;
+    const int K = g.K, nt = K / BK;
     unsigned voffA[2], voffB[2];
 #pragma unroll
     for (int i = 0; i < 2; ++i) { int R, C; stage_rc(tid * 16 + i * 8192, R, C); const int Rb = Epi::PERM ? ((R & ~31) + perm32(R & 31)) : R;
@@ -114,7 +107,7 @@
 #pragma unroll
                 for (int n = 0; n < 2; ++n) acc[a][b][m][n] = (f32x4){0.f, 0.f, 0.f, 0.f};
     bf16x8 At[4][2], B0[2][2], B1[2][2];
-    const char* cA = (const char*)(g.A + cur.seg * g.segA) + (size_t)cur.pm * tstep + (size_t)cur.kb * kstep; const char* cB = (const char*)(g.Bt + cur.seg * g.segB) + (size_t)cur.pn * tstep + (size_t)cur.kb * kstep;
+    const char* cA = (const char*)(g.A + cur.seg * g.segA) + (size_t)cur.pm * tstep; const char* cB = (const char*)(g.Bt + cur.seg * g.segB) + (size_t)cur.pn * tstep;
     if constexpr (SP2) {
         PG8_STAGE(PG8_SB(0, 0), cB, voffB); PG8_STAGE(PG8_SB(0, 1), cB + hstep, voffB); PG8_STAGE(PG8_SA(0, 0), cA, voffA); PG8_STAGE(PG8_SA(0, 1), cA + hstep, voffA);
         if (wr == 1) PG8_BAR;
@@ -130,8 +123,7 @@
     }
     for (;;) {
         const bool has_next = S.next(ui + 1, nxt);
-        const char* nA = has_next ? (const char*)(g.A + nxt.seg * g.segA) + (size_t)nxt.pm * tstep + (size_t)nxt.kb * kstep : cA; const char* nB = has_next ? (const char*)(g.Bt + nxt.seg * g.segB) + (size_t)nxt.pn * tstep + (size_t)nxt.kb * kstep : cB;
-        const int nt = cur.nkt;
+        const char* nA = has_next ? (const char*)(g.A + nxt.seg * g.segA) + (size_t)nxt.pm * tstep : cA; const char* nB = has_next ? (const char*)(g.Bt + nxt.seg * g.segB) + (size_t)nxt.pn * tstep : cB;
         for (int t = 0; t < nt; t += 2) {
             const bool last = (t == nt - 2);
             const char* a1 = cA + (size_t)(t + 1) * kstep;
@@ -221,36 +213,39 @@
 
 struct EpiResid {
     static constexpr bool PERM = false;
-    float* out; const float* gate; long long pdelta; int half;
+    const float* in0; const float* in1; float* out; const float* gate; float coef;
     __device__ __forceinline__ void operator()(const Acc& acc, const Unit& u, int wr, int wc, int fr, int fq) const {
         const int v = u.pm < 32 ? 0 : 1 + ((u.pm - 32) >> 4);
         const float* gv = gate + (size_t)v * MODW;
+        const float* in = u.pm < 32 ? in0 : in1;
         const int col0 = u.pn * BM + wc * 32 + 4 * fq;
         f32x4 g[2][2];
 #pragma unroll
         for (int bj = 0; bj < 2; ++bj)
 #pragma unroll
-            for (int n = 0; n < 2; ++n) g[bj][n] = *(const f32x4*)(gv + col0 + bj * HALF + n * 16) * (half ? 0.5f : 1.0f);
-        const bool p2 = u.part == 2;
-        const long long boff = p2 ? pdelta + 4ll * ((long long)u.slot * (BM * BM) + wc * 32 + 4 * fq)
-                                  : 4ll * ((long long)u.pm * BM * DM + col0);
-        const int pitch = p2 ? BM : DM;
-        float* base = (float*)((char*)out + boff);
-#pragma unroll
-        for (int ai = 0; ai < 2; ++ai)
+            for (int n = 0; n < 2; ++n) g[bj][n] = *(const f32x4*)(gv + col0 + bj * HALF + n * 16) * coef;
+#pragma unroll
+        for (int ai = 0; ai < 2; ++ai) {
+            f32x4 x[4][2][2];
 #pragma unroll
             for (int m = 0; m < 4; ++m) {
-                float* pr = base + (size_t)(ai * HALF + wr * 64 + m * 16 + fr) * pitch;
+                const size_t off = (size_t)(u.pm * BM + ai * HALF + wr * 64 + m * 16 + fr) * DM + col0;
 #pragma unroll
                 for (int bj = 0; bj < 2; ++bj)
 #pragma unroll
-                    for (int n = 0; n < 2; ++n) {
-                        f32x4 x = *(const f32x4*)(pr + bj * HALF + n * 16);
-                        if (p2) x = (f32x4){0.f, 0.f, 0.f, 0.f};
-                        *(f32x4*)(pr + bj * HALF + n * 16) = x + g[bj][n] * acc[ai][bj][m][n];
-                    }
-                __builtin_amdgcn_sched_barrier(0);
-            }
+                    for (int n = 0; n < 2; ++n) x[m][bj][n] = *(const f32x4*)(in + off + bj * HALF + n * 16);
+            }
+            __builtin_amdgcn_sched_barrier(0);
+#pragma unroll
+            for (int m = 0; m < 4; ++m) {
+                const size_t off = (size_t)(u.pm * BM + ai * HALF + wr * 64 + m * 16 + fr) * DM + col0;
+#pragma unroll
+                for (int bj = 0; bj < 2; ++bj)
+#pragma unroll
+                    for (int n = 0; n < 2; ++n) *(f32x4*)(out + off + bj * HALF + n * 16) = x[m][bj][n] + g[bj][n] * acc[ai][bj][m][n];
+            }
+            __builtin_amdgcn_sched_barrier(0);
+        }
     }
 };
 
@@ -350,22 +345,33 @@
         const bf16_t* Gs = GS + (size_t)u.seg * GS_STRIDE;
         const int row0 = u.pm * BM + wr * 64 + fr, col0 = u.pn * BM + wc * 32 + 8 * fq;
 #pragma unroll
-        for (int ai = 0; ai < 2; ++ai)
+        for (int ai = 0; ai < 2; ++ai) {
+            u32x4 gw[4][2], mw[4][2];
 #pragma unroll
             for (int m = 0; m < 4; ++m)
 #pragma unroll
                 for (int bj = 0; bj < 2; ++bj) {
                     const size_t off = (size_t)(row0 + ai * HALF + m * 16) * DM + col0 + bj * HALF;
-                    const u32x4 gw = *(const u32x4*)(Gs + off);
+                    gw[m][bj] = *(const u32x4*)(Gs + off);
+                    mw[m][bj] = (u32x4){0u, 0u, 0u, 0u};
+                    if (u.seg != 0) mw[m][bj] = *(const u32x4*)(Mo + off);
+                }
+            __builtin_amdgcn_sched_barrier(0);
+#pragma unroll
+            for (int m = 0; m < 4; ++m)
+#pragma unroll
+                for (int bj = 0; bj < 2; ++bj) {
+                    const size_t off = (size_t)(row0 + ai * HALF + m * 16) * DM + col0 + bj * HALF;
+                    const u32x4 g4 = gw[m][bj], m4 = mw[m][bj];
                     f32x4 h0, h1;
-                    h0[0] = bflo(gw.x) * acc[ai][bj][m][0][0]; h0[1] = bfhi(gw.x) * acc[ai][bj][m][0][1]; h0[2] = bflo(gw.y) * acc[ai][bj][m][0][2]; h0[3] = bfhi(gw.y) * acc[ai][bj][m][0][3];
-                    h1[0] = bflo(gw.z) * acc[ai][bj][m][1][0]; h1[1] = bfhi(gw.z) * acc[ai][bj][m][1][1]; h1[2] = bflo(gw.w) * acc[ai][bj][m][1][2]; h1[3] = bfhi(gw.w) * acc[ai][bj][m][1][3];
-                    if (u.seg != 0) { const u32x4 mw = *(const u32x4*)(Mo + off);
-                        h0[0] += bflo(mw.x); h0[1] += bfhi(mw.x); h0[2] += bflo(mw.y); h0[3] += bfhi(mw.y);
-                        h1[0] += bflo(mw.z); h1[1] += bfhi(mw.z); h1[2] += bflo(mw.w); h1[3] += bfhi(mw.w); }
+                    h0[0] = bflo(g4.x) * acc[ai][bj][m][0][0] + bflo(m4.x); h0[1] = bfhi(g4.x) * acc[ai][bj][m][0][1] + bfhi(m4.x);
+                    h0[2] = bflo(g4.y) * acc[ai][bj][m][0][2] + bflo(m4.y); h0[3] = bfhi(g4.y) * acc[ai][bj][m][0][3] + bfhi(m4.y);
+                    h1[0] = bflo(g4.z) * acc[ai][bj][m][1][0] + bflo(m4.z); h1[1] = bfhi(g4.z) * acc[ai][bj][m][1][1] + bfhi(m4.z);
+                    h1[2] = bflo(g4.w) * acc[ai][bj][m][1][2] + bflo(m4.w); h1[3] = bfhi(g4.w) * acc[ai][bj][m][1][3] + bfhi(m4.w);
                     *(u32x4*)(Mo + off) = pack8(h0, h1);
-                    __builtin_amdgcn_sched_barrier(0);
                 }
+            __builtin_amdgcn_sched_barrier(0);
+        }
     }
 };
 }
@@ -466,16 +472,14 @@
     }
 }
 
-__device__ __forceinline__ void adaln_phase(const float* in0, const float* in1, const float* g, const float* modl, int ish, bf16_t* U, float* xcopy, const float* fold, int gw, int ngw, int lane) {
+__device__ __forceinline__ void adaln_phase(const float* in0, const float* in1, const float* g, const float* modl, int ish, bf16_t* U, int gw, int ngw, int lane) {
     for (int row = gw; row < MTOK; row += ngw) {
         const float* xr = (row < NCTX ? in0 : in1) + (size_t)row * DM;
         const int v = row < NCTX ? 0 : 1 + ((row - NCTX) >> 12);
         const float* sh = modl + (size_t)v * MODW + ish * DM; const float* sc = sh + DM;
         f32x4 x[4]; float ss = 0.f;
 #pragma unroll
-        for (int j = 0; j < 4; ++j) { x[j] = *(const f32x4*)(xr + 256 * j + 4 * lane);
-            if (fold && row >= FOLD_ROW0) x[j] += *(const f32x4*)(fold + ((size_t)(((row - FOLD_ROW0) >> 8) * 4 + j) * 256 + (row & 255)) * 256 + 4 * lane);
-            if (xcopy && (!fold || row >= FOLD_ROW0)) *(f32x4*)(xcopy + (size_t)row * DM + 256 * j + 4 * lane) = x[j]; ss += (x[j][0] * x[j][0] + x[j][1] * x[j][1]) + (x[j][2] * x[j][2] + x[j][3] * x[j][3]); }
+        for (int j = 0; j < 4; ++j) { x[j] = *(const f32x4*)(xr + 256 * j + 4 * lane); ss += (x[j][0] * x[j][0] + x[j][1] * x[j][1]) + (x[j][2] * x[j][2] + x[j][3] * x[j][3]); }
         const float rinv = __builtin_amdgcn_rsqf(wave_sum(ss) * (1.f / DM) + EPS);
 #pragma unroll
         for (int j = 0; j < 4; ++j) {
@@ -489,7 +493,7 @@
 }
 
 namespace att {
-constexpr int PITCH = 272, KS_OFF = 0, VS_OFF = 64 * PITCH, RPB_OFF = 2 * 64 * PITCH;
+constexpr int TK = 128, PITCH = 272, KS_OFF = 0, VS_OFF = TK * PITCH, RPB_OFF = 2 * TK * PITCH;
 typedef short v4i16_t __attribute__((ext_vector_type(4)));
 __device__ __forceinline__ s16x4 vtr(const LAS char* p) { return __builtin_bit_cast(s16x4, __builtin_amdgcn_ds_read_tr16_b64_v4i16((LAS v4i16_t*)p)); }
 
@@ -498,14 +502,15 @@
 template <bool LOCAL>
 __device__ __forceinline__ void tile_compute(const LAS char* ldsb, const bf16x8 (&qf)[2], f32x4 (&O)[4], float& mrun, float& lrun,
                                              int hl, int koff, int fr, int fq, int lane, const float* rpbrow, const int (&dci)[8], unsigned vmask) {
-    constexpr int NMT = LOCAL ? 2 : 4;
+    constexpr int NMT = LOCAL ? 4 : 8;
+#define ATT_KEYOFF(mt) (LOCAL ? (((mt) >> 1) * 64 + koff + 16 * ((mt) & 1)) : 16 * (mt))
     f32x4 s[NMT];
 #pragma unroll
     for (int mt = 0; mt < NMT; ++mt) {
         s[mt] = (f32x4){0.f, 0.f, 0.f, 0.f};
 #pragma unroll
         for (int ks = 0; ks < 2; ++ks) {
-            const bf16x8 kf = *(const LAS bf16x8*)(ldsb + KS_OFF + (koff + 16 * mt + fr) * PITCH + hl * 128 + ks * 64 + fq * 16);
+            const bf16x8 kf = *(const LAS bf16x8*)(ldsb + KS_OFF + (ATT_KEYOFF(mt) + fr) * PITCH + hl * 128 + ks * 64 + fq * 16);
             s[mt] = __builtin_amdgcn_mfma_f32_16x16x32_bf16(kf, qf[ks], s[mt], 0, 0, 0);
         }
     }
@@ -515,7 +520,7 @@
 #pragma unroll
         for (int j = 0; j < 4; ++j) {
             float v = s[mt][j] * 0.125f;
-            if (LOCAL) { v += rpbrow[dci[mt * 4 + j]]; if (!((vmask >> (mt * 4 + j)) & 1u)) v = -1e30f; }
+            if (LOCAL) { v += rpbrow[(mt >> 1) * 32 + dci[(mt & 1) * 4 + j]]; if (!((vmask >> ((mt & 1) * 4 + j)) & 1u)) v = -1e30f; }
             s[mt][j] = v; tmax = fmaxf(tmax, v);
         }
     tmax = fmaxf(tmax, __shfl_xor(tmax, 16)); tmax = fmaxf(tmax, __shfl_xor(tmax, 32));
@@ -536,12 +541,13 @@
 #pragma unroll
         for (int dt = 0; dt < 4; ++dt) {
             const LAS char* vb = ldsb + VS_OFF + hl * 128 + 32 * dt + 8 * p4;
-            const s16x4 v0 = vtr(vb + (koff + 32 * kk + 4 * g + q) * PITCH);
-            const s16x4 v1 = vtr(vb + (koff + 32 * kk + 16 + 4 * g + q) * PITCH);
+            const s16x4 v0 = vtr(vb + (ATT_KEYOFF(2 * kk) + 4 * g + q) * PITCH);
+            const s16x4 v1 = vtr(vb + (ATT_KEYOFF(2 * kk + 1) + 4 * g + q) * PITCH);
             bf16x8 vf; vf[0] = v0[0]; vf[1] = v0[1]; vf[2] = v0[2]; vf[3] = v0[3]; vf[4] = v1[0]; vf[5] = v1[1]; vf[6] = v1[2]; vf[7] = v1[3];
             O[dt] = __builtin_amdgcn_mfma_f32_16x16x32_bf16(vf, pb, O[dt], 0, 0, 0);
         }
     }
+#undef ATT_KEYOFF
 }
 
 template <bool LATENT>
@@ -551,7 +557,7 @@
     const LAS char* ldsb = (const LAS char*)(LAS unsigned char*)lds;
     const int hl = wave >> 2, J = wave & 3, fr = lane & 15, fq = lane >> 4;
     const int rs = LATENT ? min(max(r - 4, 0), 56) : 0;
-    constexpr int NT = LATENT ? 16 : 4;
+    constexpr int NT = LATENT ? 8 : 2;
     int dci[8]; unsigned vmask = 0u; int koff = 0;
     if (LATENT) {
         const int qc = 16 * J + fr, wstart = min(max(qc - 8, 0), 48);
@@ -577,29 +583,29 @@
     for (int dt = 0; dt < 4; ++dt) O[dt] = (f32x4){0.f, 0.f, 0.f, 0.f};
     float mrun = -1e30f, lrun = 0.f;
     const int key0 = tid >> 4, part = tid & 15;
-    u32x4 kreg[2], vreg[2];
+    u32x4 kreg[4], vreg[4];
     auto tsrc = [&](int t) -> TileSrc {
         TileSrc s;
         if (LATENT) {
-            if (t < 8) { s.k = CK + (size_t)(t * 64) * 512 + hp * 128; s.v = CV + (size_t)(t * 64) * 512 + hp * 128; }
-            else { const size_t ro = (size_t)(keyrow0 + (rs + t - 8) * 64) * 512 + hp * 128; s.k = Kb + ro; s.v = Vb + ro; }
-        } else { const size_t ro = (size_t)(keyrow0 + t * 64) * 512 + hp * 128; s.k = Kb + ro; s.v = Vb + ro; }
+            if (t < 4) { s.k = CK + (size_t)(t * TK) * 512 + hp * 128; s.v = CV + (size_t)(t * TK) * 512 + hp * 128; }
+            else { const size_t ro = (size_t)(keyrow0 + (rs + 2 * (t - 4)) * 64) * 512 + hp * 128; s.k = Kb + ro; s.v = Vb + ro; }
+        } else { const size_t ro = (size_t)(keyrow0 + t * TK) * 512 + hp * 128; s.k = Kb + ro; s.v = Vb + ro; }
         return s;
     };
     { const TileSrc s0 = tsrc(0);
 #pragma unroll
-      for (int i = 0; i < 2; ++i) { const size_t o = (size_t)(key0 + 32 * i) * 512 + part * 8; kreg[i] = *(const u32x4*)(s0.k + o); vreg[i] = *(const u32x4*)(s0.v + o); } }
+      for (int i = 0; i < 4; ++i) { const size_t o = (size_t)(key0 + 32 * i) * 512 + part * 8; kreg[i] = *(const u32x4*)(s0.k + o); vreg[i] = *(const u32x4*)(s0.v + o); } }
     for (int t = 0; t < NT; ++t) {
         __syncthreads();
 #pragma unroll
-        for (int i = 0; i < 2; ++i) { const int lo = (key0 + 32 * i) * PITCH + part * 16;
+        for (int i = 0; i < 4; ++i) { const int lo = (key0 + 32 * i) * PITCH + part * 16;
             *(u32x4*)(lds + KS_OFF + lo) = kreg[i]; *(u32x4*)(lds + VS_OFF + lo) = vreg[i]; }
         __syncthreads();
         if (t + 1 < NT) { const TileSrc s1 = tsrc(t + 1);
 #pragma unroll
-            for (int i = 0; i < 2; ++i) { const size_t o = (size_t)(key0 + 32 * i) * 512 + part * 8; kreg[i] = *(const u32x4*)(s1.k + o); vreg[i] = *(const u32x4*)(s1.v + o); } }
-        if (LATENT && t >= 8) {
-            const int dr = (rs + t - 8) - r + 7;
+            for (int i = 0; i < 4; ++i) { const size_t o = (size_t)(key0 + 32 * i) * 512 + part * 8; kreg[i] = *(const u32x4*)(s1.k + o); vreg[i] = *(const u32x4*)(s1.v + o); } }
+        if (LATENT && t >= 4) {
+            const int dr = (rs + 2 * (t - 4)) - r + 7;
             const float* rpbrow = (const float*)(lds + RPB_OFF) + (hl * 15 + dr) * 32;
             tile_compute<true>(ldsb, qf, O, mrun, lrun, hl, koff, fr, fq, lane, rpbrow, dci, vmask);
         } else {
@@ -736,31 +742,33 @@
 #if PH_ON(2)
             const float* xin0 = lp == 0 ? inp(a, 0) : out;
             const float* xin1 = lp == 0 ? inp(a, 1) - (size_t)NCTX * DM : out;
-            adaln_phase(xin0, xin1, inp(a, 8) + lp * DM, modl, 0, (bf16_t*)(ws + WS_U), out, lp == 0 ? nullptr : (const float*)(ws + WS_PART), gw, ngw, lane);
+            adaln_phase(xin0, xin1, inp(a, 8) + lp * DM, modl, 0, (bf16_t*)(ws + WS_U), gw, ngw, lane);
 #endif
         }
         GSYNC();
 #if PH_ON(3)
         PHX(2) { BASES
-          pg8::Gemm g{(const bf16_t*)(ws + WS_U), (const bf16_t*)(ws + W_GU1), 0, 0, MTOK, 2 * DFF, DM}; pg8::Order S; S.init(MTOK, 2 * DFF, DM, Gp, bxp, 1, 0);
+          pg8::Gemm g{(const bf16_t*)(ws + WS_U), (const bf16_t*)(ws + W_GU1), 0, 0, MTOK, 2 * DFF, DM}; pg8::Order S; S.init(MTOK, 2 * DFF, Gp, bxp, 1);
           pg8::EpiSwiGLU E{(bf16_t*)(ws + WS_H)}; pg8::gemm_phase<pg8::EpiSwiGLU, true, true>(ldsg, g, S, E); }
 #endif
         GSYNC();
 #if PH_ON(4)
         PHX(3) { BASES
-          pg8::Gemm g{(const bf16_t*)(ws + WS_H), (const bf16_t*)(ws + W_D1), 0, 0, MTOK, DM, DFF}; pg8::Order S; S.init(MTOK, DM, DFF, Gp, bxp, 1, 1);
-          pg8::EpiResid E{out, modl + 2 * DM, (long long)((unsigned long long)(ws + WS_PART) - (unsigned long long)out), 1}; pg8::gemm_phase<pg8::EpiResid, true, true>(ldsg, g, S, E); }
+          const float* xin0 = lp == 0 ? inp(a, 0) : out;
+          const float* xin1 = lp == 0 ? inp(a, 1) - (size_t)NCTX * DM : out;
+          pg8::Gemm g{(const bf16_t*)(ws + WS_H), (const bf16_t*)(ws + W_D1), 0, 0, MTOK, DM, DFF}; pg8::Order S; S.init(MTOK, DM, Gp, bxp, 1);
+          pg8::EpiResid E{xin0, xin1, out, modl + 2 * DM, 0.5f}; pg8::gemm_phase<pg8::EpiResid, true, true>(ldsg, g, S, E); }
 #endif
         GSYNC();
 #if PH_ON(14)
         PHX(4) { TIDS BASES
-          adaln_phase(out, out, inp(a, 12) + lp * DM, modl, 3, (bf16_t*)(ws + WS_U), out, (const float*)(ws + WS_PART), gw, ngw, lane); }
+          adaln_phase(out, out, inp(a, 12) + lp * DM, modl, 3, (bf16_t*)(ws + WS_U), gw, ngw, lane); }
 #endif
         GSYNC();
 #if PH_ON(5)
         PHX(5) { BASES
           float* newk = out + (size_t)MTOK * DM; float* newv = newk + (size_t)32 * 2 * 256 * 512;
-          pg8::Gemm g{(const bf16_t*)(ws + WS_U), (const bf16_t*)(ws + W_IN), 0, 0, MTOK, 4096, DM}; pg8::Order S; S.init(MTOK, 4096, DM, Gp, bxp, 1, 0);
+          pg8::Gemm g{(const bf16_t*)(ws + WS_U), (const bf16_t*)(ws + W_IN), 0, 0, MTOK, 4096, DM}; pg8::Order S; S.init(MTOK, 4096, Gp, bxp, 1);
           pg8::EpiWin E{(bf16_t*)(ws + WS_GLU), (bf16_t*)(ws + WS_CH), (bf16_t*)(ws + WS_BG), (bf16_t*)(ws + WS_Q), (bf16_t*)(ws + WS_K), (bf16_t*)(ws + WS_V),
                         inp(a, 21) + lp * 64, inp(a, 22) + lp * 64, newk, newv, lp};
           pg8::gemm_phase<pg8::EpiWin, true, true>(ldsg, g, S, E); }
@@ -803,47 +811,40 @@
 #if PH_ON(6)
         PHX(7) { BASES
           const bf16_t* Wg = (const bf16_t*)(ws + W_IN) + (size_t)4096 * DM;
-          pg8::Gemm g{(const bf16_t*)(ws + WS_U), Wg, 0, 0, MTOK, 3072, DM}; pg8::Order S; S.init(MTOK, 3072, DM, Gp, bxp, 1, 0);
+          pg8::Gemm g{(const bf16_t*)(ws + WS_U), Wg, 0, 0, MTOK, 3072, DM}; pg8::Order S; S.init(MTOK, 3072, Gp, bxp, 1);
           pg8::EpiGates E{(bf16_t*)(ws + WS_GS)}; pg8::gemm_phase<pg8::EpiGates, true, true>(ldsg, g, S, E); }
 #endif
         GSYNC();
 #if PH_ON(7)
         PHX(8) { BASES
-          pg8::Gemm g{(const bf16_t*)(ws + WS_BG), (const bf16_t*)(ws + W_B), BR_STRIDE, WO_STRIDE, MTOK, DM, 512}; pg8::Order S; S.init(MTOK, DM, 512, Gp, bxp, 3, 0);
+          pg8::Gemm g{(const bf16_t*)(ws + WS_BG), (const bf16_t*)(ws + W_B), BR_STRIDE, WO_STRIDE, MTOK, DM, 512}; pg8::Order S; S.init(MTOK, DM, Gp, bxp, 3);
           pg8::EpiM E{(const bf16_t*)(ws + WS_GS), (bf16_t*)(ws + WS_U)}; pg8::gemm_phase<pg8::EpiM, true, true>(ldsg, g, S, E); }
 #endif
         GSYNC();
 #if PH_ON(8)
         PHX(9) { BASES
-          pg8::Gemm g{(const bf16_t*)(ws + WS_U), (const bf16_t*)(ws + W_M), 0, 0, MTOK, DM, DM}; pg8::Order S; S.init(MTOK, DM, DM, Gp, bxp, 1, 1);
-          pg8::EpiResid E{out, modl + 5 * DM, (long long)((unsigned long long)(ws + WS_PART) - (unsigned long long)out), 0}; pg8::gemm_phase<pg8::EpiResid, true, true>(ldsg, g, S, E); }
+          pg8::Gemm g{(const bf16_t*)(ws + WS_U), (const bf16_t*)(ws + W_M), 0, 0, MTOK, DM, DM}; pg8::Order S; S.init(MTOK, DM, Gp, bxp, 1);
+          pg8::EpiResid E{out, out, out, modl + 5 * DM, 1.0f}; pg8::gemm_phase<pg8::EpiResid, true, true>(ldsg, g, S, E); }
 #endif
         GSYNC();
 #if PH_ON(14)
         PHX(10) { TIDS BASES
-          adaln_phase(out, out, inp(a, 26) + lp * DM, modl, 6, (bf16_t*)(ws + WS_U), out, (const float*)(ws + WS_PART), gw, ngw, lane); }
+          adaln_phase(out, out, inp(a, 26) + lp * DM, modl, 6, (bf16_t*)(ws + WS_U), gw, ngw, lane); }
 #endif
         GSYNC();
 #if PH_ON(9)
         PHX(11) { BASES
-          pg8::Gemm g{(const bf16_t*)(ws + WS_U), (const bf16_t*)(ws + W_GU2), 0, 0, MTOK, 2 * DFF, DM}; pg8::Order S; S.init(MTOK, 2 * DFF, DM, Gp, bxp, 1, 0);
+          pg8::Gemm g{(const bf16_t*)(ws + WS_U), (const bf16_t*)(ws + W_GU2), 0, 0, MTOK, 2 * DFF, DM}; pg8::Order S; S.init(MTOK, 2 * DFF, Gp, bxp, 1);
           pg8::EpiSwiGLU E{(bf16_t*)(ws + WS_H)}; pg8::gemm_phase<pg8::EpiSwiGLU, true, true>(ldsg, g, S, E); }
 #endif
         GSYNC();
 #if PH_ON(10)
         PHX(12) { BASES
-          pg8::Gemm g{(const bf16_t*)(ws + WS_H), (const bf16_t*)(ws + W_D2), 0, 0, MTOK, DM, DFF}; pg8::Order S; S.init(MTOK, DM, DFF, Gp, bxp, 1, 1);
-          pg8::EpiResid E{out, modl + 8 * DM, (long long)((unsigned long long)(ws + WS_PART) - (unsigned long long)out), 1}; pg8::gemm_phase<pg8::EpiResid, true, true>(ldsg, g, S, E); }
-#endif
-        GSYNC();
-    }
-    { const int l = 1; TIDS BASES
-      const float* fold = (const float*)(ws + WS_PART);
-      for (int idx = gtid; idx < (MTOK - FOLD_ROW0) * 256; idx += nthreads) {
-          const int row = FOLD_ROW0 + (idx >> 8), c4 = idx & 255, j = c4 >> 6, ln = c4 & 63;
-          float* o = out + (size_t)row * DM + 256 * j + 4 * ln;
-          *(f32x4*)o = *(const f32x4*)o + *(const f32x4*)(fold + ((size_t)(((row - FOLD_ROW0) >> 8) * 4 + j) * 256 + (row & 255)) * 256 + 4 * ln);
-      } }
+          pg8::Gemm g{(const bf16_t*)(ws + WS_H), (const bf16_t*)(ws + W_D2), 0, 0, MTOK, DM, DFF}; pg8::Order S; S.init(MTOK, DM, Gp, bxp, 1);
+          pg8::EpiResid E{out, out, out, modl + 8 * DM, 0.5f}; pg8::gemm_phase<pg8::EpiResid, true, true>(ldsg, g, S, E); }
+#endif
+        if (l == 0) GSYNC();
+    }
 }
 
 extern "C" void kernel_launch(void* const* d_in, const int* in_sizes, int n_in, void* d_out, int out_size, void* d_ws, size_t ws_size, hipStream_t stream) {
```

Measured after the change: 5.882 ms. 3.6% less time.
